# Optimization experiments

Hardware: AMD Instinct MI355X
Metric: run time of the kernel (lower is better)

Reference implementation:

```python
"""Hybrid decoder trunk (Hymba-style parallel head groups).

Each of DEPTH layers: pre-RMSNorm -> ONE combined input projection whose columns are
partitioned between two head groups that read the same normalised input:
  group A: sliding-window (128) grouped-query attention with learned per-head sinks
           (gpt-oss style) and full-head-dim rotary (theta 1e4), computed in banded blocks;
  group B: multi-head latent attention (DeepSeek-V3 style) with low-rank q / kv compression,
           RMSNorm on the latents and a decoupled shared rotary key, causal over all
           positions, swept in 128-query blocks.
Group outputs are RMS-normalised per group (learned gains), concatenated, and mapped by ONE
output projection; plain residual add; then pre-RMSNorm SwiGLU FFN with residual add.
16 learned meta tokens are prepended before layer 0 and dropped at the end; final RMSNorm.

Inputs: x (BATCH, SEQ, D_MODEL) float32 plus stacked per-layer parameters.
Output: (BATCH, SEQ, D_MODEL).
"""
import jax, jax.numpy as jnp
from jax import lax

D_MODEL = 1024
BATCH = 8
SEQ = 4096
DEPTH = 4

N_META = 16
BLOCK = 128
WINDOW = 128
ROPE_THETA = 10000.0
EPS = 1e-6
NEG = -1e30
SWA_HEADS = 8
SWA_KV_HEADS = 2
SWA_HEAD_DIM = 64
SWA_GROUP = SWA_HEADS // SWA_KV_HEADS
MLA_HEADS = 8
MLA_Q_RANK = 256
MLA_KV_RANK = 128
MLA_NOPE_DIM = 64
MLA_ROPE_DIM = 32
MLA_V_DIM = 64
MLA_QK_DIM = MLA_NOPE_DIM + MLA_ROPE_DIM
SWA_Q_W = SWA_HEADS * SWA_HEAD_DIM
SWA_KV_W = SWA_KV_HEADS * SWA_HEAD_DIM
MLA_OUT_W = MLA_HEADS * MLA_V_DIM
MIX_W = SWA_Q_W + MLA_OUT_W
IN_W = SWA_Q_W + 2 * SWA_KV_W + MLA_Q_RANK + MLA_KV_RANK + MLA_ROPE_DIM
D_FF = -(-8 * D_MODEL // (3 * 256)) * 256


def rmsnorm(x, g):
    xf = x.astype(jnp.float32)
    y = xf * lax.rsqrt(jnp.mean(xf * xf, axis=-1, keepdims=True) + EPS)
    return (y * g.astype(jnp.float32)).astype(x.dtype)


def rope(x, pos):
    d = x.shape[-1]
    inv = ROPE_THETA ** (-jnp.arange(0, d, 2, dtype=jnp.float32) / d)
    ang = pos[:, None] * inv[None, :]
    cos = jnp.cos(ang)[:, None, :]
    sin = jnp.sin(ang)[:, None, :]
    xf = x.astype(jnp.float32)
    x1, x2 = xf[..., : d // 2], xf[..., d // 2:]
    return jnp.concatenate([x1 * cos - x2 * sin, x2 * cos + x1 * sin], -1).astype(x.dtype)


def swa_sink_attention(q, k, v, sinks, key_valid):
    B, T, _, D = q.shape
    nb = T // BLOCK
    qb = q.reshape(B, nb, BLOCK, SWA_KV_HEADS, SWA_GROUP, D)
    kb = k.reshape(B, nb, BLOCK, SWA_KV_HEADS, D)
    vb = v.reshape(B, nb, BLOCK, SWA_KV_HEADS, D)
    prev = lambda a: jnp.concatenate([jnp.zeros_like(a[:, :1]), a[:, :-1]], axis=1)
    kw = jnp.concatenate([prev(kb), kb], axis=2)
    vw = jnp.concatenate([prev(vb), vb], axis=2)
    s = jnp.einsum("bnqhgd,bnkhd->bhgnqk", qb, kw,
                   preferred_element_type=jnp.float32) * (D ** -0.5)
    qpos = jnp.arange(T).reshape(nb, BLOCK)
    kpos = jnp.concatenate([qpos - BLOCK, qpos], axis=1)
    kv_ok = key_valid.reshape(nb, BLOCK)
    kv_ok = jnp.concatenate(
        [jnp.concatenate([jnp.zeros((1, BLOCK), bool), kv_ok[:-1]], 0), kv_ok], 1)
    diff = qpos[:, :, None] - kpos[:, None, :]
    mask = (diff >= 0) & (diff < WINDOW) & kv_ok[:, None, :]
    s = jnp.where(mask, s, NEG)
    sink = jnp.broadcast_to(
        sinks.astype(jnp.float32).reshape(SWA_KV_HEADS, SWA_GROUP)[None, :, :, None, None, None],
        s.shape[:-1] + (1,))
    p = jax.nn.softmax(jnp.concatenate([s, sink], axis=-1), axis=-1)[..., :-1]
    o = jnp.einsum("bhgnqk,bnkhd->bnqhgd", p.astype(v.dtype), vw)
    return o.reshape(B, T, SWA_HEADS * D)


def causal_block_attention(q, k, v, key_valid):
    B, T, H, dqk = q.shape
    nb = T // BLOCK
    scale = dqk ** -0.5
    qb = jnp.moveaxis(q.reshape(B, nb, BLOCK, H, dqk), 1, 0)
    kpos = jnp.arange(T)

    def one_block(args):
        qblk, i = args
        s = jnp.einsum("bqhd,bkhd->bhqk", qblk, k,
                       preferred_element_type=jnp.float32) * scale
        qpos = i * BLOCK + jnp.arange(BLOCK)
        mask = (kpos[None, :] <= qpos[:, None]) & key_valid[None, :]
        p = jax.nn.softmax(jnp.where(mask, s, NEG), axis=-1)
        return jnp.einsum("bhqk,bkhd->bqhd", p.astype(v.dtype), v)

    o = lax.map(one_block, (qb, jnp.arange(nb)))
    return jnp.moveaxis(o, 0, 1).reshape(B, T, H * v.shape[-1])


def setup_inputs(seed: int = 0) -> dict:
    key = jax.random.key(seed)
    ks = jax.random.split(key, 20)
    f32 = jnp.float32
    nrm = lambda k, shape, scale: jax.random.normal(k, shape, f32) * scale
    gain = lambda k, shape: 1.0 + 0.02 * jax.random.normal(k, shape, f32)
    return {
        "x": nrm(ks[0], (BATCH, SEQ, D_MODEL), 1.0),
        "meta_tokens": nrm(ks[1], (N_META, D_MODEL), 1.0),
        "attn_norm": gain(ks[2], (DEPTH, D_MODEL)),
        "w_in": nrm(ks[3], (DEPTH, D_MODEL, IN_W), D_MODEL ** -0.5),
        "q_norm": gain(ks[4], (DEPTH, MLA_Q_RANK)),
        "w_q_up": nrm(ks[5], (DEPTH, MLA_Q_RANK, MLA_HEADS * MLA_QK_DIM), MLA_Q_RANK ** -0.5),
        "kv_norm": gain(ks[6], (DEPTH, MLA_KV_RANK)),
        "w_kv_up": nrm(ks[7], (DEPTH, MLA_KV_RANK, MLA_HEADS * (MLA_NOPE_DIM + MLA_V_DIM)),
                        MLA_KV_RANK ** -0.5),
        "sinks": nrm(ks[8], (DEPTH, SWA_HEADS), 1.0),
        "out_norm_swa": gain(ks[9], (DEPTH, SWA_Q_W)),
        "out_norm_mla": gain(ks[10], (DEPTH, MLA_OUT_W)),
        "w_o": nrm(ks[11], (DEPTH, MIX_W, D_MODEL), MIX_W ** -0.5),
        "ffn_norm": gain(ks[12], (DEPTH, D_MODEL)),
        "w_gate": nrm(ks[13], (DEPTH, D_MODEL, D_FF), D_MODEL ** -0.5),
        "w_up": nrm(ks[14], (DEPTH, D_MODEL, D_FF), D_MODEL ** -0.5),
        "w_down": nrm(ks[15], (DEPTH, D_FF, D_MODEL), D_FF ** -0.5),
        "final_norm": gain(ks[16], (D_MODEL,)),
    }


def reference(x, meta_tokens, attn_norm, w_in, q_norm, w_q_up, kv_norm, w_kv_up, sinks,
              out_norm_swa, out_norm_mla, w_o, ffn_norm, w_gate, w_up, w_down, final_norm):
    B, S, D = x.shape
    front = (-N_META) % BLOCK
    back = (-S) % BLOCK
    T = front + N_META + S + back
    h = jnp.concatenate([
        jnp.zeros((B, front, D), x.dtype),
        jnp.broadcast_to(meta_tokens.astype(x.dtype)[None], (B, N_META, D)),
        x,
        jnp.zeros((B, back, D), x.dtype)], axis=1)
    idx = jnp.arange(T)
    key_valid = (idx >= front) & (idx < front + N_META + S)
    pos = (idx - front).astype(jnp.float32)

    o1 = SWA_Q_W
    o2 = o1 + SWA_KV_W
    o3 = o2 + SWA_KV_W
    o4 = o3 + MLA_Q_RANK
    o5 = o4 + MLA_KV_RANK
    for l in range(DEPTH):
        u = rmsnorm(h, attn_norm[l])
        proj = u @ w_in[l]
        q_a = rope(proj[..., :o1].reshape(B, T, SWA_HEADS, SWA_HEAD_DIM), pos)
        k_a = rope(proj[..., o1:o2].reshape(B, T, SWA_KV_HEADS, SWA_HEAD_DIM), pos)
        v_a = proj[..., o2:o3].reshape(B, T, SWA_KV_HEADS, SWA_HEAD_DIM)
        out_a = swa_sink_attention(q_a, k_a, v_a, sinks[l], key_valid)
        q_b = (rmsnorm(proj[..., o3:o4], q_norm[l]) @ w_q_up[l]).reshape(
            B, T, MLA_HEADS, MLA_QK_DIM)
        kv_b = (rmsnorm(proj[..., o4:o5], kv_norm[l]) @ w_kv_up[l]).reshape(
            B, T, MLA_HEADS, MLA_NOPE_DIM + MLA_V_DIM)
        k_rope = rope(proj[..., o5:][:, :, None, :], pos)
        q_full = jnp.concatenate(
            [q_b[..., :MLA_NOPE_DIM], rope(q_b[..., MLA_NOPE_DIM:], pos)], axis=-1)
        k_full = jnp.concatenate(
            [kv_b[..., :MLA_NOPE_DIM],
             jnp.broadcast_to(k_rope, (B, T, MLA_HEADS, MLA_ROPE_DIM))], axis=-1)
        v_b = kv_b[..., MLA_NOPE_DIM:]
        out_b = causal_block_attention(q_full, k_full, v_b, key_valid)
        mix = jnp.concatenate([rmsnorm(out_a, out_norm_swa[l]),
                               rmsnorm(out_b, out_norm_mla[l])], axis=-1)
        h = h + mix @ w_o[l]
        u = rmsnorm(h, ffn_norm[l])
        h = h + (jax.nn.silu(u @ w_gate[l]) * (u @ w_up[l])) @ w_down[l]

    h = rmsnorm(h, final_norm)
    start = front + N_META
    return h[:, start:start + S]
```

## Files before the change

### kernel.hip

```cpp
#include <hip/hip_runtime.h>
#include <hip/hip_cooperative_groups.h>
#include <cstdio>
#include <cstdint>
namespace cg = cooperative_groups;

constexpr int BATCH = 8, SEQ = 4096, DM = 1024, DEPTH = 4, NMETA = 16, FRONT = 112, TT = 4224;
constexpr int MROWS = BATCH * TT;
constexpr int INW = 1184, INP = 1280, DFF = 2816, GUP = 2 * DFF;
constexpr float RMS_EPS = 1e-6f;
constexpr float LOG2E = 1.4426950408889634f;
constexpr float LOG2_THETA = 13.287712379549449f;
constexpr float INV_2PI = 0.15915494309189535f;

namespace pg8 {
#define PG8_LAS __attribute__((address_space(3)))
typedef unsigned short bf16_t;
typedef short bf16x8 __attribute__((ext_vector_type(8)));
typedef float f32x4 __attribute__((ext_vector_type(4)));
typedef unsigned u32x4 __attribute__((ext_vector_type(4)));
constexpr int BM = 256, BK = 64, HALF = 128, HTB = HALF * BK * 2  , STAGE_BYTES = 8 * HTB, NXCD = 8, WGM = 8;

__host__ __device__ __forceinline__ int lds_byte(int r, int c) { const int st = (r >> 4) * 2 + (c >> 5), rr = r & 15, cc = c & 31, ob = rr * 64 + cc * 2; return st * 1024 + (ob ^ (((ob >> 9) & 1) << 5)); }
__host__ __device__ __forceinline__ void stage_rc(int b, int& R, int& C) { const int st = b / 1024, sb = b % 1024, swz = sb ^ (((sb >> 9) & 1) << 5); R = (st >> 1) * 16 + swz / 64; C = (st & 1) * 32 + (swz % 64) / 2; }
__host__ __device__ __forceinline__ int perm32(int rho) { const int n = rho >> 4, i = rho & 15; return 8 * (i >> 2) + 4 * n + (i & 3); }

struct Unit { int pm, pn; };
struct Gemm { const bf16_t* A; const bf16_t* Bt; int M, N, K; int apad; };

struct StaticOrder {
    int nM, nN, nwg, G, c;
    __host__ __device__ void init(int M, int N, int G_, int c_) { nM = M / BM; nN = N / BM; nwg = nM * nN; G = G_; c = c_; }
    __host__ __device__ bool next(int i, Unit& u) const {
        const long L = (long)i * G + c; if (L >= nwg) return false;
        int wgid = (int)L; { const int q = nwg / NXCD, r = nwg % NXCD, xcd = wgid % NXCD, off = wgid / NXCD; wgid = (xcd < r ? xcd * (q + 1) : r * (q + 1) + (xcd - r) * q) + off; }
        const int nig = WGM * nN, gid = wgid / nig, fm = gid * WGM, gsz = (nM - fm) < WGM ? (nM - fm) : WGM;
        u.pm = fm + ((wgid % nig) % gsz); u.pn = (wgid % nig) / gsz; return true;
    }
    __device__ __forceinline__ void a_ready(const Unit&) const {}
    __device__ __forceinline__ void done(const Unit&) const {}
};

__device__ __forceinline__ unsigned cvt_pk_bf16(float lo, float hi) { unsigned r; asm volatile("v_cvt_pk_bf16_f32 %0, %1, %2" : "=v"(r) : "v"(lo), "v"(hi)); return r; }

template <int NM, int NN> struct OrderCT {
    static_assert(NM % 8 == 0 || NM % 8 == 4, "last M group must be 8 or 4 tiles");
    int G, c;
    __device__ __forceinline__ void init(int G_, int c_) { G = G_; c = c_; }
    __device__ __forceinline__ bool next(int i, Unit& u) const {
        constexpr int nwg = NM * NN, q = nwg / NXCD, r = nwg % NXCD, nig = WGM * NN;
        const int L = i * G + c; if (L >= nwg) return false;
        const int xcd = L & (NXCD - 1), off = L >> 3;
        const int wgid = (xcd < r ? xcd * (q + 1) : r * (q + 1) + (xcd - r) * q) + off;
        const int gid = wgid / nig, rem = wgid - gid * nig, fm = gid * WGM;
        const int sh = (NM - fm) < WGM ? 2 : 3;
        u.pm = fm + (rem & ((1 << sh) - 1)); u.pn = rem >> sh; return true;
    }
    __device__ __forceinline__ void a_ready(const Unit&) const {}
    __device__ __forceinline__ void done(const Unit&) const {}
};
typedef unsigned u32x2 __attribute__((ext_vector_type(2)));
__device__ __forceinline__ void st_bf16x4(bf16_t* p, f32x4 v) { u32x2 w; w.x = cvt_pk_bf16(v[0], v[1]); w.y = cvt_pk_bf16(v[2], v[3]); *(u32x2*)p = w; }
__device__ __forceinline__ float sum16(const float* part, int row) {
    const f32x4* p = (const f32x4*)(part + (size_t)row * 16); const f32x4 a = p[0], b = p[1], c = p[2], d = p[3];
    return (((a.x + a.y) + (a.z + a.w)) + ((b.x + b.y) + (b.z + b.w))) + (((c.x + c.y) + (c.z + c.w)) + ((d.x + d.y) + (d.z + d.w)));
}
__device__ __forceinline__ float sum4(const float* part, int row) { const f32x4 a = *(const f32x4*)(part + (size_t)row * 4); return (a.x + a.y) + (a.z + a.w); }
__device__ __forceinline__ float rsq(float x) { return 1.0f / sqrtf(x); }
__device__ __forceinline__ float sq4(f32x4 v) { return (v[0] * v[0] + v[1] * v[1]) + (v[2] * v[2] + v[3] * v[3]); }
#define EPI_ROWS(ai, m) for (int ai = 0; ai < 2; ++ai) for (int m = 0; m < 4; ++m)
#define EPI_ROW(u, ai, m) ((u).pm * BM + (ai) * HALF + wr * 64 + (m) * 16 + fr)

__device__ __forceinline__ int prow_of(int m) { return m + (m >> 12) * 128 + 128; }
#define EPI_NB (META ? BATCH : 1)
#define EPI_PROW(row, b) (META ? (size_t)((b) * TT + FRONT + (row)) : (size_t)prow_of(row))
#define EPI_MAIN_LOOP(CALL) _Pragma("unroll") for (int ai = 0; ai < 2; ++ai) _Pragma("unroll") for (int m = 0; m < 4; ++m) { asm volatile("" ::: "memory"); const int row = EPI_ROW(u, ai, m); \
        const f32x4 a_[2][2] = {{acc[ai][0][m][0], acc[ai][0][m][1]}, {acc[ai][1][m][0], acc[ai][1][m][1]}}; CALL; }

template <bool META> struct EpiIn {
    static constexpr bool PERM = false, AFTER_DRAIN = false, MIDSCALE = false;
    const float* hss; bf16_t *qa, *ka, *va, *qlat, *kvlat, *kr; float *ssq_q, *ssq_kv;
    __device__ __forceinline__ void mid(f32x4 (&)[2][2][4][2], const Unit&, int, int, int, int) const {}
    __device__ __forceinline__ void row_epi(const f32x4 (&a)[2][2], int row, int pn, int wc, int fr, int fq) const {
        const float rs = rsq(sum16(hss, row) * (1.0f / DM) + RMS_EPS);
        if (pn <= 2) {
            const bool is_kr = (pn == 2 && wc == 2);
            if (pn == 2 && wc == 3) return;
            const float pos = META ? (float)row : (float)((row & 4095) + NMETA);
#pragma unroll
            for (int n = 0; n < 2; ++n) {
                if (is_kr && n == 1) continue;
                const f32x4 x1 = a[0][n] * rs, x2 = a[1][n] * rs; f32x4 o1, o2;
#pragma unroll
                for (int e = 0; e < 4; ++e) { const float inv = is_kr ? __builtin_amdgcn_exp2f(-(float)(4 * fq + e) * (LOG2_THETA / 16.0f)) : __builtin_amdgcn_exp2f(-(float)(16 * n + 4 * fq + e) * (LOG2_THETA / 32.0f));
                    const float ang = pos * inv; float rev = ang * INV_2PI; rev = rev - floorf(rev);
                    const float sn = __builtin_amdgcn_sinf(rev), cs = __builtin_amdgcn_cosf(rev); o1[e] = x1[e] * cs - x2[e] * sn; o2[e] = x2[e] * cs + x1[e] * sn; }
#pragma unroll
                for (int b = 0; b < EPI_NB; ++b) { const size_t pr = EPI_PROW(row, b); bf16_t* d; int half;
                    if (pn < 2) { d = qa + pr * 512 + (4 * pn + wc) * 64 + 16 * n + 4 * fq; half = 32; }
                    else if (!is_kr) { d = ka + pr * 128 + wc * 64 + 16 * n + 4 * fq; half = 32; }
                    else { d = kr + pr * 32 + 4 * fq; half = 16; }
                    st_bf16x4(d, o1); st_bf16x4(d + half, o2); }
            }
        } else if (pn == 3) {
            float ss = 0.f;
#pragma unroll
            for (int n = 0; n < 2; ++n) { const int c = 32 * wc + 16 * n + 4 * fq; const f32x4 v = a[0][n] * rs, w = a[1][n] * rs;
#pragma unroll
                for (int b = 0; b < EPI_NB; ++b) st_bf16x4(va + EPI_PROW(row, b) * 128 + c, v);
                st_bf16x4(kvlat + (size_t)row * 128 + c, w); ss += sq4(w); }
            ss += __shfl_xor(ss, 16); ss += __shfl_xor(ss, 32);
            if (fq == 0) ssq_kv[(size_t)row * 4 + wc] = ss;
        } else {
            float ss = 0.f;
#pragma unroll
            for (int bj = 0; bj < 2; ++bj)
#pragma unroll
                for (int n = 0; n < 2; ++n) { const int c = 128 * bj + 32 * wc + 16 * n + 4 * fq; const f32x4 v = a[bj][n] * rs; st_bf16x4(qlat + (size_t)row * 256 + c, v); ss += sq4(v); }
            ss += __shfl_xor(ss, 16); ss += __shfl_xor(ss, 32);
            if (fq == 0) ssq_q[(size_t)row * 4 + wc] = ss;
        }
    }
    __device__ __forceinline__ void operator()(const f32x4 (&acc)[2][2][4][2], const Unit& u, int wr, int wc, int fr, int fq) const { EPI_MAIN_LOOP(row_epi(a_, row, u.pn, wc, fr, fq)) }
};

template <bool META> struct EpiQup {
    static constexpr bool PERM = false, AFTER_DRAIN = false, MIDSCALE = false;
    const float* ssq_q; bf16_t* qm;
    __device__ __forceinline__ void mid(f32x4 (&)[2][2][4][2], const Unit&, int, int, int, int) const {}
    __device__ __forceinline__ void row_epi(const f32x4 (&a)[2][2], int row, int pn, int wc, int fr, int fq) const {
        const float rs = rsq(sum4(ssq_q, row) * (1.0f / 256.0f) + RMS_EPS);
        if (pn < 2) {
#pragma unroll
            for (int bj = 0; bj < 2; ++bj)
#pragma unroll
                for (int n = 0; n < 2; ++n) { const int head = 4 * pn + 2 * bj + (wc >> 1), d = 32 * (wc & 1) + 16 * n + 4 * fq; const f32x4 v = a[bj][n] * rs;
#pragma unroll
                    for (int b = 0; b < EPI_NB; ++b) st_bf16x4(qm + EPI_PROW(row, b) * 768 + head * 96 + d, v); }
        } else {
            const float pos = META ? (float)row : (float)((row & 4095) + NMETA);
#pragma unroll
            for (int n = 0; n < 2; ++n) { const int head = 2 * wc + n; const f32x4 x1 = a[0][n] * rs, x2 = a[1][n] * rs; f32x4 o1, o2;
#pragma unroll
                for (int e = 0; e < 4; ++e) { const float inv = __builtin_amdgcn_exp2f(-(float)(4 * fq + e) * (LOG2_THETA / 16.0f)); const float ang = pos * inv; float rev = ang * INV_2PI; rev = rev - floorf(rev);
                    const float sn = __builtin_amdgcn_sinf(rev), cs = __builtin_amdgcn_cosf(rev); o1[e] = x1[e] * cs - x2[e] * sn; o2[e] = x2[e] * cs + x1[e] * sn; }
#pragma unroll
                for (int b = 0; b < EPI_NB; ++b) { bf16_t* qrow = qm + EPI_PROW(row, b) * 768; st_bf16x4(qrow + head * 96 + 64 + 4 * fq, o1); st_bf16x4(qrow + head * 96 + 80 + 4 * fq, o2); } }
        }
    }
    __device__ __forceinline__ void operator()(const f32x4 (&acc)[2][2][4][2], const Unit& u, int wr, int wc, int fr, int fq) const { EPI_MAIN_LOOP(row_epi(a_, row, u.pn, wc, fr, fq)) }
};

template <bool META> struct EpiKvup {
    static constexpr bool PERM = false, AFTER_DRAIN = false, MIDSCALE = false;
    const float* ssq_kv; bf16_t *kn, *vb;
    __device__ __forceinline__ void mid(f32x4 (&)[2][2][4][2], const Unit&, int, int, int, int) const {}
    __device__ __forceinline__ void row_epi(const f32x4 (&a)[2][2], int row, int pn, int wc, int fr, int fq) const {
        bf16_t* dst = (pn < 2 ? kn : vb) + (pn & 1) * 256;
        const float rs = rsq(sum4(ssq_kv, row) * (1.0f / 128.0f) + RMS_EPS);
#pragma unroll
        for (int bj = 0; bj < 2; ++bj)
#pragma unroll
            for (int n = 0; n < 2; ++n) { const f32x4 v = a[bj][n] * rs;
#pragma unroll
                for (int b = 0; b < EPI_NB; ++b) st_bf16x4(dst + EPI_PROW(row, b) * 512 + 128 * bj + 32 * wc + 16 * n + 4 * fq, v); }
    }
    __device__ __forceinline__ void operator()(const f32x4 (&acc)[2][2][4][2], const Unit& u, int wr, int wc, int fr, int fq) const { EPI_MAIN_LOOP(row_epi(a_, row, u.pn, wc, fr, fq)) }
};

struct EpiResid {
    static constexpr bool PERM = false, AFTER_DRAIN = false;
    float* H; bf16_t* HB; float* hss_out; const float* ssq_o;
    __device__ __forceinline__ void resid_row(const f32x4 (&a)[2][2], int row, float rs, int pn, int wc, int fr, int fq) const {
        float ss = 0.f;
#pragma unroll
        for (int bj = 0; bj < 2; ++bj)
#pragma unroll
            for (int n = 0; n < 2; ++n) { const size_t off = (size_t)row * DM + pn * BM + 128 * bj + 32 * wc + 16 * n + 4 * fq;
                const u32x2 hw = *(const u32x2*)(HB + off); f32x4 hv; hv[0] = __builtin_bit_cast(float, hw.x << 16); hv[1] = __builtin_bit_cast(float, hw.x & 0xffff0000u); hv[2] = __builtin_bit_cast(float, hw.y << 16); hv[3] = __builtin_bit_cast(float, hw.y & 0xffff0000u);
                hv = hv + a[bj][n] * rs; st_bf16x4(HB + off, hv); ss += sq4(hv); }
        ss += __shfl_xor(ss, 16); ss += __shfl_xor(ss, 32);
        if (fq == 0) hss_out[(size_t)row * 16 + 4 * pn + wc] = ss;
    }
    __device__ __forceinline__ void two_scales(size_t prow, float& f, float& rb) const {
        const f32x4* p = (const f32x4*)(ssq_o + prow * 16); const f32x4 a = p[0], b = p[1], c = p[2], d = p[3];
        const float sa = ((a.x + a.y) + (a.z + a.w)) + ((b.x + b.y) + (b.z + b.w)), sb = ((c.x + c.y) + (c.z + c.w)) + ((d.x + d.y) + (d.z + d.w));
        const float va = sa * (1.0f / 512.0f) + RMS_EPS, vb = sb * (1.0f / 512.0f) + RMS_EPS; f = sqrtf(vb / va); rb = rsq(vb);
    }
};
template <bool META> struct EpiOut : EpiResid {
    static constexpr bool MIDSCALE = true;
    PG8_LAS unsigned char* xlds;
    __device__ __forceinline__ void prep(const Unit& u, int wid, int wr, int lane) const {
        PG8_LAS float* tab = (PG8_LAS float*)(xlds + wid * 1024);
#pragma unroll
        for (int j = 0; j < 2; ++j) { const int idx = lane + 64 * j; const int row = u.pm * BM + (idx >> 6) * HALF + wr * 64 + (idx & 63);
            float f, rb; two_scales((size_t)prow_of(row), f, rb); tab[2 * idx] = f; tab[2 * idx + 1] = rb; }
    }
    __device__ __forceinline__ void mid(f32x4 (&acc)[2][2][4][2], const Unit& u, int wr, int wc, int fr, int fq) const {
        const int wid = wr * 4 + wc; const PG8_LAS float* tab = (const PG8_LAS float*)(xlds + wid * 1024);
#pragma unroll
        for (int ai = 0; ai < 2; ++ai)
#pragma unroll
            for (int m = 0; m < 4; ++m) {
                const float f = tab[2 * (ai * 64 + m * 16 + fr)];
#pragma unroll
                for (int bj = 0; bj < 2; ++bj)
#pragma unroll
                    for (int n = 0; n < 2; ++n) acc[ai][bj][m][n] *= f;
            }
    }
    __device__ __forceinline__ void operator()(const f32x4 (&acc)[2][2][4][2], const Unit& u, int wr, int wc, int fr, int fq) const {
        const PG8_LAS float* tab = (const PG8_LAS float*)(xlds + (wr * 4 + wc) * 1024);
        EPI_MAIN_LOOP(resid_row(a_, row, tab[2 * (ai * 64 + m * 16 + fr) + 1], u.pn, wc, fr, fq))
    }
    __device__ __forceinline__ void mid_row(f32x4 (&a)[2][2], int row) const { float f, rb; two_scales((size_t)(FRONT + row), f, rb);
#pragma unroll
        for (int bj = 0; bj < 2; ++bj)
#pragma unroll
            for (int n = 0; n < 2; ++n) a[bj][n] *= f; }
    __device__ __forceinline__ void row_epi(const f32x4 (&a)[2][2], int row, int pn, int wc, int fr, int fq) const { float f, rb; two_scales((size_t)(FRONT + row), f, rb); resid_row(a, row, rb, pn, wc, fr, fq); }
};
template <bool META> struct EpiDown : EpiResid {
    static constexpr bool MIDSCALE = false;
    __device__ __forceinline__ void mid(f32x4 (&)[2][2][4][2], const Unit&, int, int, int, int) const {}
    __device__ __forceinline__ void row_epi(const f32x4 (&a)[2][2], int row, int pn, int wc, int fr, int fq) const { resid_row(a, row, 1.0f, pn, wc, fr, fq); }
    __device__ __forceinline__ void operator()(const f32x4 (&acc)[2][2][4][2], const Unit& u, int wr, int wc, int fr, int fq) const { EPI_MAIN_LOOP(resid_row(a_, row, 1.0f, u.pn, wc, fr, fq)) }
};

template <bool META> struct EpiGU {
    static constexpr bool PERM = false, AFTER_DRAIN = false, MIDSCALE = false;
    const float* hss; bf16_t* act;
    __device__ __forceinline__ void mid(f32x4 (&)[2][2][4][2], const Unit&, int, int, int, int) const {}
    __device__ __forceinline__ void row_epi(const f32x4 (&a)[2][2], int row, int pn, int wc, int fr, int fq) const {
        const float rs = rsq(sum16(hss, row) * (1.0f / DM) + RMS_EPS);
#pragma unroll
        for (int n = 0; n < 2; ++n) { const f32x4 g = a[0][n] * rs, up = a[1][n] * rs; f32x4 o;
#pragma unroll
            for (int e = 0; e < 4; ++e) o[e] = g[e] * up[e] * __builtin_amdgcn_rcpf(1.0f + __builtin_amdgcn_exp2f(-g[e] * LOG2E));
            st_bf16x4(act + (size_t)row * DFF + 128 * pn + 32 * wc + 16 * n + 4 * fq, o); }
    }
    __device__ __forceinline__ void operator()(const f32x4 (&acc)[2][2][4][2], const Unit& u, int wr, int wc, int fr, int fq) const { EPI_MAIN_LOOP(row_epi(a_, row, u.pn, wc, fr, fq)) }
};

template <int K, class Epi>
__device__ __forceinline__ void skinny_phase(PG8_LAS unsigned char* lds, const bf16_t* A16, const bf16_t* Bt, int NN, const Epi& E, int wg0) {
    int tid_ = threadIdx.x; asm volatile("" : "+v"(tid_));
    const int tid = tid_, lane = tid & 63, wid = __builtin_amdgcn_readfirstlane(tid >> 6), fr = lane & 15, fq = lane >> 4;
    constexpr int nk = K / 32, NJ = (nk + 7) / 8;
    const int G = (int)gridDim.x; int first = (int)blockIdx.x - wg0; if (first < 0) first += G;
    for (int task = first; task < 4 * NN; task += G) {
        const int pn = task >> 2, wc = task & 3;
        f32x4 a[2][2];
#pragma unroll
        for (int bj = 0; bj < 2; ++bj)
#pragma unroll
            for (int n = 0; n < 2; ++n) a[bj][n] = (f32x4){0.f, 0.f, 0.f, 0.f};
        bool scaled = false;
        const bf16_t* ap = A16 + (size_t)fr * K + 8 * fq;
        const bf16_t* bp = Bt + (size_t)(256 * pn + 32 * wc + fr) * K + 8 * fq;
#pragma unroll 4
        for (int j = 0; j < NJ; ++j) {
            const int it = wid + 8 * j; if (it >= nk) break;
            const int k0 = 32 * it;
            if constexpr (Epi::MIDSCALE) { if (!scaled && k0 >= (K >> 1)) { E.mid_row(a, fr); scaled = true; } }
            const bf16x8 av = *(const bf16x8*)(ap + k0);
#pragma unroll
            for (int bj = 0; bj < 2; ++bj)
#pragma unroll
                for (int n = 0; n < 2; ++n) { const bf16x8 bv = *(const bf16x8*)(bp + (size_t)(128 * bj + 16 * n) * K + k0);
                    a[bj][n] = __builtin_amdgcn_mfma_f32_16x16x32_bf16(bv, av, a[bj][n], 0, 0, 0); }
        }
        if constexpr (Epi::MIDSCALE) { if (!scaled) E.mid_row(a, fr); }
        PG8_LAS f32x4* red = (PG8_LAS f32x4*)lds;
#pragma unroll
        for (int bj = 0; bj < 2; ++bj)
#pragma unroll
            for (int n = 0; n < 2; ++n) red[(wid * 64 + lane) * 4 + bj * 2 + n] = a[bj][n];
        __syncthreads();
        if (wid == 0) {
#pragma unroll
            for (int w = 1; w < 8; ++w)
#pragma unroll
                for (int bj = 0; bj < 2; ++bj)
#pragma unroll
                    for (int n = 0; n < 2; ++n) a[bj][n] += red[(w * 64 + lane) * 4 + bj * 2 + n];
            E.row_epi(a, fr, pn, wc, fr, fq);
        }
        __syncthreads();
    }
}
template <class Epi, class Sched, bool ALIGN_EPI = false, bool SP2 = false>
__device__ __forceinline__ void gemm_phase(PG8_LAS unsigned char* lds, const Gemm g, const Sched& S, const Epi& E) {
    int tid_ = threadIdx.x; asm volatile("" : "+v"(tid_));
    const int tid = tid_, wid = __builtin_amdgcn_readfirstlane(tid >> 6), lane = tid & 63, wr = wid >> 2, wc = wid & 3, fr = lane & 15, fq = lane >> 4;
    int K_ = g.K; asm volatile("" : "+s"(K_)); const int K = K_, nt = K / BK;
    unsigned voffA[2], voffB[2];
#pragma unroll
    for (int i = 0; i < 2; ++i) { int R, C; stage_rc(tid * 16 + i * 8192, R, C); const int Rb = Epi::PERM ? ((R & ~31) + perm32(R & 31)) : R;
        voffA[i] = (unsigned)(R * K + C) * 2u; voffB[i] = (unsigned)(Rb * K + C) * 2u; }
    const size_t kstep = (size_t)(BK * 2);
    const size_t hstep = (size_t)HALF * K * 2;
    const size_t tstep = 2 * hstep;
    const unsigned ldsw = (unsigned)wid * 1024u;
    const int aoff = lds_byte(wr * 64 + fr, fq * 8), boff = lds_byte(wc * 32 + fr, fq * 8);
#define PG8_SA(b, h) (((b) * 2 + (h)) * HTB)
#define PG8_SB(b, h) ((4 + (b) * 2 + (h)) * HTB)
#define PG8_STAGE(bufoff, gbase, voff) do { _Pragma("unroll") for (int _i = 0; _i < 2; ++_i) \
        __builtin_amdgcn_global_load_lds((const unsigned*)((const char*)(gbase) + (voff)[_i]), (PG8_LAS unsigned*)(lds + (bufoff) + ldsw + _i * 8192), 16, 0, 0); } while (0)
#define PG8_LDA(dst, b, h) do { _Pragma("unroll") for (int m = 0; m < 4; ++m) _Pragma("unroll") for (int k = 0; k < 2; ++k) dst[m][k] = *(const PG8_LAS bf16x8*)(lds + PG8_SA(b, h) + aoff + m * 2048 + k * 1024); } while (0)
#define PG8_LDB(dst, b, h) do { _Pragma("unroll") for (int n = 0; n < 2; ++n) _Pragma("unroll") for (int k = 0; k < 2; ++k) dst[n][k] = *(const PG8_LAS bf16x8*)(lds + PG8_SB(b, h) + boff + n * 2048 + k * 1024); } while (0)
#define PG8_MMA(ai, bj, At, Bt) do { __builtin_amdgcn_s_setprio(1); _Pragma("unroll") for (int m = 0; m < 4; ++m) _Pragma("unroll") for (int n = 0; n < 2; ++n) _Pragma("unroll") for (int k = 0; k < 2; ++k) \
        acc[ai][bj][m][n] = __builtin_amdgcn_mfma_f32_16x16x32_bf16(Bt[n][k], At[m][k], acc[ai][bj][m][n], 0, 0, 0); __builtin_amdgcn_s_setprio(0); } while (0)
#define PG8_WAIT_V(n) asm volatile("s_waitcnt vmcnt(" #n ")" ::: "memory")
#define PG8_WAIT_L(n) asm volatile("s_waitcnt lgkmcnt(" #n ")" ::: "memory")
#define PG8_BAR __builtin_amdgcn_s_barrier()
#define PG8_SCHED __builtin_amdgcn_sched_barrier(0)
    Unit cur, nxt; int ui = 0;
    if (!S.next(0, cur)) return;
    f32x4 acc[2][2][4][2];
#pragma unroll
    for (int a = 0; a < 2; ++a)
#pragma unroll
        for (int b = 0; b < 2; ++b)
#pragma unroll
            for (int m = 0; m < 4; ++m)
#pragma unroll
                for (int n = 0; n < 2; ++n) acc[a][b][m][n] = (f32x4){0.f, 0.f, 0.f, 0.f};
    bf16x8 At[4][2], B0[2][2], B1[2][2];
    const char* cA = (const char*)g.A + (size_t)cur.pm * tstep + (g.apad ? (size_t)((cur.pm >> 4) * 128 + 128) * (size_t)K * 2 : (size_t)0); const char* cB = (const char*)g.Bt + (size_t)cur.pn * tstep;
    S.a_ready(cur);
    if constexpr (SP2) {
        PG8_STAGE(PG8_SB(0, 0), cB, voffB); PG8_STAGE(PG8_SB(0, 1), cB + hstep, voffB); PG8_STAGE(PG8_SA(0, 0), cA, voffA); PG8_STAGE(PG8_SA(0, 1), cA + hstep, voffA);
        if (wr == 1) PG8_BAR;
        PG8_WAIT_V(2); PG8_BAR;
        PG8_STAGE(PG8_SB(1, 0), cB + kstep, voffB); PG8_STAGE(PG8_SA(1, 0), cA + kstep, voffA); PG8_STAGE(PG8_SB(1, 1), cB + hstep + kstep, voffB);
        PG8_WAIT_V(6); PG8_BAR;
    } else {
        PG8_STAGE(PG8_SB(0, 0), cB, voffB); PG8_STAGE(PG8_SA(0, 0), cA, voffA); PG8_STAGE(PG8_SB(0, 1), cB + hstep, voffB); PG8_STAGE(PG8_SA(0, 1), cA + hstep, voffA);
        if (wr == 1) PG8_BAR;
        PG8_WAIT_V(4); PG8_BAR;
        PG8_STAGE(PG8_SB(1, 0), cB + kstep, voffB); PG8_STAGE(PG8_SA(1, 0), cA + kstep, voffA); PG8_STAGE(PG8_SB(1, 1), cB + hstep + kstep, voffB);
        PG8_WAIT_V(6); PG8_BAR;
    }
    for (;;) {
        const bool has_next = S.next(ui + 1, nxt);
        if constexpr (Epi::MIDSCALE) E.prep(cur, wid, wr, lane);
        const char* nA = has_next ? (const char*)g.A + (size_t)nxt.pm * tstep + (g.apad ? (size_t)((nxt.pm >> 4) * 128 + 128) * (size_t)K * 2 : (size_t)0) : cA; const char* nB = has_next ? (const char*)g.Bt + (size_t)nxt.pn * tstep : cB;
        for (int t = 0; t < nt; t += 2) {
            const bool last = (t == nt - 2);
            if constexpr (Epi::MIDSCALE) { if (t == (nt >> 1)) E.mid(acc, cur, wr, wc, fr, fq); }
            const char* a1 = cA + (size_t)(t + 1) * kstep;
            const char* a2 = last ? nA : cA + (size_t)(t + 2) * kstep; const char* b2 = last ? nB : cB + (size_t)(t + 2) * kstep;
            const char* a3 = a2 + kstep; const char* b3 = b2 + kstep;
            if (last && has_next) S.a_ready(nxt);
            if constexpr (SP2) {
            PG8_LDB(B0, 0, 0); PG8_LDB(B1, 0, 1); PG8_SCHED; PG8_LDA(At, 0, 0); PG8_STAGE(PG8_SA(1, 1), a1 + hstep, voffA);
            PG8_WAIT_V(8); PG8_WAIT_L(0); PG8_BAR; PG8_MMA(0, 0, At, B0); PG8_MMA(0, 1, At, B1); PG8_BAR; PG8_SCHED;
            PG8_LDA(At, 0, 1); PG8_STAGE(PG8_SB(0, 0), b2, voffB); PG8_STAGE(PG8_SB(0, 1), b2 + hstep, voffB); PG8_STAGE(PG8_SA(0, 0), a2, voffA);
            PG8_WAIT_V(8); PG8_WAIT_L(0); PG8_BAR; PG8_MMA(1, 0, At, B0); PG8_MMA(1, 1, At, B1); PG8_BAR; PG8_SCHED;
            PG8_LDB(B0, 1, 0); PG8_LDB(B1, 1, 1); PG8_SCHED; PG8_LDA(At, 1, 0); PG8_STAGE(PG8_SA(0, 1), a2 + hstep, voffA);
            PG8_WAIT_V(8); PG8_WAIT_L(0); PG8_BAR; PG8_MMA(0, 0, At, B0); PG8_MMA(0, 1, At, B1); PG8_BAR; PG8_SCHED;
            PG8_LDA(At, 1, 1); PG8_STAGE(PG8_SB(1, 0), b3, voffB); PG8_STAGE(PG8_SB(1, 1), b3 + hstep, voffB); PG8_STAGE(PG8_SA(1, 0), a3, voffA);
            PG8_WAIT_V(8); PG8_WAIT_L(0); PG8_BAR; PG8_MMA(1, 0, At, B0); PG8_MMA(1, 1, At, B1); PG8_BAR; PG8_SCHED;
            } else {
            PG8_LDB(B0, 0, 0); PG8_SCHED; PG8_LDA(At, 0, 0); PG8_STAGE(PG8_SA(1, 1), a1 + hstep, voffA);
            PG8_WAIT_L(8); PG8_BAR; PG8_WAIT_L(0); PG8_MMA(0, 0, At, B0); PG8_BAR; PG8_SCHED;
            PG8_LDB(B1, 0, 1); PG8_STAGE(PG8_SB(0, 0), b2, voffB);
            PG8_BAR; PG8_WAIT_L(0); PG8_MMA(0, 1, At, B1); PG8_BAR;
            PG8_LDA(At, 0, 1); PG8_STAGE(PG8_SA(0, 0), a2, voffA);
            PG8_BAR; PG8_WAIT_L(0); PG8_MMA(1, 0, At, B0); PG8_BAR; PG8_SCHED;
            PG8_STAGE(PG8_SB(0, 1), b2 + hstep, voffB);
            PG8_WAIT_V(6); PG8_BAR; PG8_MMA(1, 1, At, B1); PG8_BAR;
            PG8_LDB(B0, 1, 0); PG8_SCHED; PG8_LDA(At, 1, 0); PG8_STAGE(PG8_SA(0, 1), a2 + hstep, voffA);
            PG8_WAIT_L(8); PG8_BAR; PG8_WAIT_L(0); PG8_MMA(0, 0, At, B0); PG8_BAR; PG8_SCHED;
            PG8_LDB(B1, 1, 1); PG8_STAGE(PG8_SB(1, 0), b3, voffB);
            PG8_BAR; PG8_WAIT_L(0); PG8_MMA(0, 1, At, B1); PG8_BAR;
            PG8_LDA(At, 1, 1); PG8_STAGE(PG8_SA(1, 0), a3, voffA);
            PG8_BAR; PG8_WAIT_L(0); PG8_MMA(1, 0, At, B0); PG8_BAR; PG8_SCHED;
            PG8_STAGE(PG8_SB(1, 1), b3 + hstep, voffB);
            PG8_WAIT_V(6); PG8_BAR; PG8_MMA(1, 1, At, B1); PG8_BAR;
            }
        }
        if constexpr (ALIGN_EPI) { if (wr == 0) PG8_BAR; }
        if constexpr (!Epi::AFTER_DRAIN) { E(acc, cur, wr, wc, fr, fq); S.done(cur); }
        if (!has_next) break;
#pragma unroll
        for (int a = 0; a < 2; ++a)
#pragma unroll
            for (int b = 0; b < 2; ++b)
#pragma unroll
                for (int m = 0; m < 4; ++m)
#pragma unroll
                    for (int n = 0; n < 2; ++n) acc[a][b][m][n] = (f32x4){0.f, 0.f, 0.f, 0.f};
        cur = nxt; cA = nA; cB = nB; ++ui;
        if constexpr (ALIGN_EPI) { if (wr == 1) PG8_BAR; }
    }
    PG8_WAIT_V(0);
    if constexpr (!ALIGN_EPI) { if (wr == 0) PG8_BAR; }
    PG8_BAR;
    if constexpr (Epi::AFTER_DRAIN) { E.fused(acc, cur, wr, wc, fr, fq, lds, wid, lane); S.done(cur); }
#undef PG8_SA
#undef PG8_SB
#undef PG8_STAGE
#undef PG8_LDA
#undef PG8_LDB
#undef PG8_MMA
#undef PG8_WAIT_V
#undef PG8_WAIT_L
#undef PG8_BAR
#undef PG8_SCHED
}
}
namespace att {
#define ALAS __attribute__((address_space(3)))
typedef unsigned short bf16_t;
typedef short bf16x8 __attribute__((ext_vector_type(8)));
typedef short s16x4 __attribute__((ext_vector_type(4)));
typedef float f32x16 __attribute__((ext_vector_type(16)));
typedef unsigned u32x4 __attribute__((ext_vector_type(4)));
typedef float f32x2_t __attribute__((ext_vector_type(2))); typedef __bf16 bf16x2_t __attribute__((ext_vector_type(2)));
constexpr int KPMAX = 208, VP = 144, KSZ = 64 * KPMAX, VSZ = 64 * VP;
constexpr int OFF_V = 2 * KSZ, OFF_SCR = OFF_V + 2 * VSZ, OFF_Q = OFF_SCR + 8 * 256, LDS_BYTES = OFF_Q + 64;
constexpr float NEGF = -1e30f, THR = 6.0f;
__device__ __forceinline__ int crow(int r, int hi) { return (r & 3) + 8 * (r >> 2) + 4 * hi; }
__device__ __forceinline__ unsigned cvtpk(float lo, float hi) { f32x2_t v = {lo, hi}; bf16x2_t b = __builtin_convertvector(v, bf16x2_t); return __builtin_bit_cast(unsigned, b); }
__device__ __forceinline__ bf16x8 pack8(const f32x16& p, int s) { u32x4 w; w.x = cvtpk(p[8 * s], p[8 * s + 1]); w.y = cvtpk(p[8 * s + 2], p[8 * s + 3]); w.z = cvtpk(p[8 * s + 4], p[8 * s + 5]); w.w = cvtpk(p[8 * s + 6], p[8 * s + 7]); return __builtin_bit_cast(bf16x8, w); }
typedef short v4i16_t __attribute__((ext_vector_type(4)));
__device__ __forceinline__ s16x4 vtr(const ALAS unsigned char* p) { return __builtin_bit_cast(s16x4, __builtin_amdgcn_ds_read_tr16_b64_v4i16((ALAS v4i16_t*)p)); }
__device__ __forceinline__ unsigned short f2bf(float f) { unsigned u = __builtin_bit_cast(unsigned, f); return (unsigned short)((u + 0x7fffu + ((u >> 16) & 1u)) >> 16); }

template <int DQK, bool SWA>
__device__ __forceinline__ void attn_unit(ALAS unsigned char* lds, const bf16_t* Qp, int qpitch, const bf16_t* Kp, int kpitch, const bf16_t* Krp, const bf16_t* Vp, int vpitch,
                                          bf16_t* Op, float* ssq, float sink2, int b, int qb) {
    constexpr int KP = DQK * 2 + 16, NS = DQK / 16;
    int tid_ = threadIdx.x; asm volatile("" : "+v"(tid_));
    const int tid = tid_, lane = tid & 63, wid = __builtin_amdgcn_readfirstlane(tid >> 6), r = lane & 31, h = lane >> 5;
    const size_t rowbase = (size_t)b * TT;
    const int q0 = qb * 256, q0w = q0 + wid * 32;
    const bool wave_valid = q0w < TT;
    const int NT = (q0 + 256) / 64 < TT / 64 ? (q0 + 256) / 64 : TT / 64;
    int t0 = 1; if (SWA) { t0 = (q0 - 128) / 64; if (t0 < 1) t0 = 1; }
    ALAS float* scr = (ALAS float*)(lds + OFF_SCR + wid * 256);
    bf16x8 qf[NS];
    { const int qr = (q0w + r) < TT ? (q0w + r) : TT - 1; const bf16_t* qrow = Qp + (rowbase + qr) * (size_t)qpitch;
#pragma unroll
      for (int s = 0; s < NS; ++s) qf[s] = *(const bf16x8*)(qrow + 16 * s + 8 * h); }
    const int srow = tid >> 3, sch = tid & 7, rrow = (tid >> 2) & 63, rch = tid & 3;
    u32x4 kregA, vregA, rregA = {0u, 0u, 0u, 0u}, kregB, vregB, rregB = {0u, 0u, 0u, 0u};
#define AT_GLOAD(t, S) do { const size_t kr_ = rowbase + 64 * (t) + srow; kreg##S = *(const u32x4*)(Kp + kr_ * (size_t)kpitch + sch * 8); vreg##S = *(const u32x4*)(Vp + kr_ * (size_t)vpitch + sch * 8); \
        if (DQK == 96) { if (tid < 256) rreg##S = *(const u32x4*)(Krp + (rowbase + 64 * (t) + rrow) * 32 + rch * 8); } } while (0)
#define AT_LSTORE(buf, S) do { *(ALAS u32x4*)(lds + (buf) * KSZ + srow * KP + sch * 16) = kreg##S; *(ALAS u32x4*)(lds + OFF_V + (buf) * VSZ + srow * VP + sch * 16) = vreg##S; \
        if (DQK == 96) { if (tid < 256) *(ALAS u32x4*)(lds + (buf) * KSZ + rrow * KP + 128 + rch * 16) = rreg##S; } } while (0)
    AT_GLOAD(t0, A); AT_LSTORE(0, A);
    if (t0 + 1 < NT) AT_GLOAD(t0 + 1, A);
    __syncthreads();
    float mrun = SWA ? sink2 : NEGF, lrun = (SWA && h == 0) ? 1.0f : 0.0f;
    f32x16 o0, o1;
#pragma unroll
    for (int i = 0; i < 16; ++i) { o0[i] = 0.f; o1[i] = 0.f; }
    const int q = q0w + r;
#define AT_PV(P, rowoff) do { \
                { const s16x4 lo = vtr(vb_ + (rowoff) * VP), hi = vtr(vb_ + ((rowoff) + 8) * VP); const bf16x8 vf = __builtin_shufflevector(lo, hi, 0, 1, 2, 3, 4, 5, 6, 7); o0 = __builtin_amdgcn_mfma_f32_32x32x16_bf16(P, vf, o0, 0, 0, 0); } \
                { const s16x4 lo = vtr(vb_ + (rowoff) * VP + 64), hi = vtr(vb_ + ((rowoff) + 8) * VP + 64); const bf16x8 vf = __builtin_shufflevector(lo, hi, 0, 1, 2, 3, 4, 5, 6, 7); o1 = __builtin_amdgcn_mfma_f32_32x32x16_bf16(P, vf, o1, 0, 0, 0); } } while (0)
#define AT_STEP(t, LS, SS) do { \
        const int buf = (t - t0) & 1; \
        if (t + 2 < NT) AT_GLOAD(t + 2, LS); \
        const int kfirst = 64 * t; \
        bool active = wave_valid && (kfirst <= q0w + 31); \
        if (SWA) active = active && (kfirst + 63 >= q0w - 127); \
        if (active) { \
            f32x16 s0, s1; \
_Pragma("unroll") \
            for (int i = 0; i < 16; ++i) { s0[i] = 0.f; s1[i] = 0.f; } \
            const ALAS unsigned char* kb = lds + buf * KSZ + r * KP + h * 16; \
_Pragma("unroll") \
            for (int s = 0; s < NS; ++s) { const bf16x8 k0 = *(const ALAS bf16x8*)(kb + s * 32), k1 = *(const ALAS bf16x8*)(kb + 32 * KP + s * 32); \
                s0 = __builtin_amdgcn_mfma_f32_32x32x16_bf16(k0, qf[s], s0, 0, 0, 0); s1 = __builtin_amdgcn_mfma_f32_32x32x16_bf16(k1, qf[s], s1, 0, 0, 0); } \
            const bool need_mask = SWA || (t == 1) || (kfirst + 63 > q0w); \
            if (need_mask) { \
_Pragma("unroll") \
                for (int i = 0; i < 16; ++i) { const int key = kfirst + crow(i, h), key1 = key + 32; \
                    bool ok0 = (key <= q) && (key >= FRONT), ok1 = (key1 <= q) && (key1 >= FRONT); \
                    if (SWA) { ok0 = ok0 && (q - key < 128); ok1 = ok1 && (q - key1 < 128); } \
                    s0[i] = ok0 ? s0[i] : NEGF; s1[i] = ok1 ? s1[i] : NEGF; } \
            } \
            float rm = fmaxf(s0[0], s1[0]); \
_Pragma("unroll") \
            for (int i = 1; i < 16; ++i) rm = fmaxf(rm, fmaxf(s0[i], s1[i])); \
            rm = fmaxf(rm, __shfl_xor(rm, 32)); \
            if (__any(rm > mrun + THR)) { \
                const float mn = fmaxf(mrun, rm), f = __builtin_amdgcn_exp2f(mrun - mn); mrun = mn; lrun *= f; \
                if (h == 0) scr[r] = f; \
_Pragma("unroll") \
                for (int i = 0; i < 16; ++i) { const float fi = scr[crow(i, h)]; o0[i] *= fi; o1[i] *= fi; } \
            } \
            float ls = 0.f; \
_Pragma("unroll") \
            for (int i = 0; i < 16; ++i) { s0[i] = __builtin_amdgcn_exp2f(s0[i] - mrun); s1[i] = __builtin_amdgcn_exp2f(s1[i] - mrun); ls += s0[i] + s1[i]; } \
            lrun += ls; \
            const bf16x8 p0 = pack8(s0, 0), p1 = pack8(s0, 1), p2 = pack8(s1, 0), p3 = pack8(s1, 1); \
            const ALAS unsigned char* vb_ = lds + OFF_V + buf * VSZ + (4 * h + ((lane & 15) >> 2)) * VP + ((lane >> 4) & 1) * 32 + (lane & 3) * 8; \
            AT_PV(p0, 0); AT_PV(p1, 16); AT_PV(p2, 32); AT_PV(p3, 48); \
        } \
        if (t + 1 < NT) AT_LSTORE(buf ^ 1, SS); \
        __syncthreads(); \
    } while (0)
    {
        int t = t0;
        for (; t + 1 < NT; t += 2) { AT_STEP(t, B, A); const int t1 = t + 1; AT_STEP(t1, A, B); }
        if (t < NT) AT_STEP(t, B, A);
    }
#undef AT_STEP
#undef AT_PV
#undef AT_GLOAD
#undef AT_LSTORE
    if (wave_valid) {
        const float lt = lrun + __shfl_xor(lrun, 32);
        if (h == 0) scr[32 + r] = lt;
#pragma unroll
        for (int i = 0; i < 16; ++i) {
            const float li = scr[32 + crow(i, h)], inv = li > 0.f ? 1.0f / li : 0.f;
            const float a = o0[i] * inv, c = o1[i] * inv; const size_t row = rowbase + q0w + crow(i, h);
            Op[row * 1024 + r] = f2bf(a); Op[row * 1024 + 32 + r] = f2bf(c);
            float ss = a * a + c * c;
            ss += __shfl_xor(ss, 1); ss += __shfl_xor(ss, 2); ss += __shfl_xor(ss, 4); ss += __shfl_xor(ss, 8); ss += __shfl_xor(ss, 16);
            if (r == 0) ssq[row * 16] = ss;
        }
    }
    __syncthreads();
}
}
typedef unsigned short bf16;
#define LAS __attribute__((address_space(3)))
constexpr size_t MiB = 1u << 20;
constexpr int NWAVES = 8, NTHREADS = 512;
constexpr int LDS_BYTES = 147456;
static_assert(att::LDS_BYTES <= 131072, "attention LDS");
constexpr size_t WS_CTL = 0, CTL_BYTES = 65536;
constexpr size_t WS_H = 1 * MiB;
constexpr size_t WS_HB = WS_H + (size_t)MROWS * DM * 4;
constexpr size_t WS_W = WS_HB + (size_t)MROWS * DM * 2;
constexpr size_t WL_IN = 0, WL_Q = WL_IN + (size_t)INP * DM * 2, WL_KV = WL_Q + (size_t)768 * 256 * 2, WL_O = WL_KV + (size_t)1024 * 128 * 2,
                 WL_GU = WL_O + (size_t)DM * DM * 2, WL_D = WL_GU + (size_t)GUP * DM * 2, WL_END = WL_D + (size_t)DM * DFF * 2;
constexpr size_t WBUF = 22 * MiB;
static_assert(WL_END <= WBUF, "weight buffer");
constexpr size_t WS_PART = WS_W + 2 * WBUF;
constexpr size_t P_HSSA = 0, P_HSSB = P_HSSA + (size_t)MROWS * 64, P_SSQO = P_HSSB + (size_t)MROWS * 64, P_SSQQ = P_SSQO + (size_t)MROWS * 64, P_SSQKV = P_SSQQ + (size_t)MROWS * 16, P_END = P_SSQKV + (size_t)MROWS * 16;
constexpr size_t PM_H = (P_END + 255) & ~(size_t)255, PM_HB = PM_H + 16 * DM * 4, PM_HSSA = PM_HB + 16 * DM * 2, PM_HSSB = PM_HSSA + 1024, PM_SSQQ = PM_HSSB + 1024, PM_SSQKV = PM_SSQQ + 256,
                 PM_QLAT = PM_SSQKV + 256, PM_KVLAT = PM_QLAT + 16 * 256 * 2, PM_ACT = PM_KVLAT + 16 * 128 * 2, PM_END = PM_ACT + 16 * DFF * 2;
static_assert(PM_END <= 8 * MiB, "partials");
constexpr int MC = BATCH * SEQ;
constexpr size_t WS_R = WS_PART + 8 * MiB;
constexpr size_t R_QA = 0, R_KA = R_QA + (size_t)MROWS * 512 * 2, R_VA = R_KA + (size_t)MROWS * 128 * 2, R_QLAT = R_VA + (size_t)MROWS * 128 * 2, R_KVLAT = R_QLAT + (size_t)MROWS * 256 * 2,
                 R_KR = R_KVLAT + (size_t)MROWS * 128 * 2, R_QM = R_KR + (size_t)MROWS * 32 * 2, R_KN = R_QM + (size_t)MROWS * 768 * 2, R_VB = R_KN + (size_t)MROWS * 512 * 2,
                 R_O = R_VB + (size_t)MROWS * 512 * 2, R_END = R_O + (size_t)MROWS * 1024 * 2;
constexpr size_t R_ACT = 0;
static_assert((size_t)MROWS * DFF * 2 <= R_END, "act overlay");
constexpr size_t WS_END = WS_R + R_END;
static_assert(WS_END <= 512 * MiB, "workspace must fit 512 MiB");

struct Args {
    const float *x, *meta, *attn_norm, *w_in, *q_norm, *w_q_up, *kv_norm, *w_kv_up, *sinks, *out_norm_swa, *out_norm_mla, *w_o, *ffn_norm, *w_gate, *w_up, *w_down, *final_norm;
    float* out; unsigned char* ws; int ph_lo, ph_hi;
};

__device__ __forceinline__ unsigned f2bf_u(float f) { unsigned u = __builtin_bit_cast(unsigned, f); return (u + 0x7fffu + ((u >> 16) & 1u)) >> 16; }
__device__ __forceinline__ unsigned pk2(float lo, float hi) { return f2bf_u(lo) | (f2bf_u(hi) << 16); }
__device__ __forceinline__ float wave_sum(float v) {
#pragma unroll
    for (int o = 1; o < 64; o <<= 1) v += __shfl_xor(v, o);
    return v;
}

__device__ __forceinline__ int src_in(int np) { const int pn = np >> 8, bj = (np >> 7) & 1, o = np & 127;
    if (pn < 2) return (4 * pn + (o >> 5)) * 64 + (o & 31) + 32 * bj;
    if (pn == 2) { if (o < 64) return 512 + (o >> 5) * 64 + (o & 31) + 32 * bj; if (o < 80) return 1152 + (o - 64) + 16 * bj; return -1; }
    if (pn == 3) return bj ? 1024 + o : 640 + o;
    return 768 + 128 * bj + o; }
__device__ __forceinline__ int src_qup(int np) { const int pn = np >> 8, op = np & 255;
    if (pn < 2) return (4 * pn + (op >> 6)) * 96 + (op & 63);
    const int bj = op >> 7, o = op & 127; return (o >> 4) * 96 + 64 + (o & 15) + 16 * bj; }
__device__ __forceinline__ int src_kvup(int np) { const int pn = np >> 8, op = np & 255; return (4 * (pn & 1) + (op >> 6)) * 128 + (pn >= 2 ? 64 : 0) + (op & 63); }

template <int MODE>
__device__ __forceinline__ void conv_item(const float* W, const float* W2, const float* gain, const float* gain2, int K, int Nsrc, bf16* WT, LAS float* scr, int item, int nblk, int lane) {
    const int kb = item / nblk, nb = item % nblk, k0 = 64 * kb, n0 = 32 * nb;
    const int np = n0 + (lane & 31);
    int src; float cs = 1.0f; const float* Wp = W;
    if (MODE == 0) { src = src_in(np); if (np < 512) cs = 0.125f * LOG2E; }
    else if (MODE == 1) { src = src_qup(np); cs = 0.10206207261596577f * LOG2E; }
    else if (MODE == 2) src = src_kvup(np);
    else if (MODE == 4) { src = 128 * (np >> 8) + (np & 127); if ((np >> 7) & 1) Wp = W2; }
    else src = np;
#pragma unroll 8
    for (int i = 0; i < 32; ++i) { const int kk = 2 * i + (lane >> 5), k = k0 + kk;
        float g = 1.0f; if (MODE == 3) g = (k < 512) ? gain[k] : gain2[k - 512]; else if (MODE != 5) g = gain[k];
        scr[kk * 33 + (lane & 31)] = (src >= 0) ? Wp[(size_t)k * Nsrc + src] * g * cs : 0.0f; }
    asm volatile("s_waitcnt lgkmcnt(0)" ::: "memory");
    const int c = lane & 7;
#pragma unroll
    for (int j = 0; j < 4; ++j) { const int n = (lane >> 3) + 8 * j; const LAS float* s = scr + (8 * c) * 33 + n;
        pg8::u32x4 o; o.x = pk2(s[0 * 33], s[1 * 33]); o.y = pk2(s[2 * 33], s[3 * 33]); o.z = pk2(s[4 * 33], s[5 * 33]); o.w = pk2(s[6 * 33], s[7 * 33]);
        *(pg8::u32x4*)(WT + (size_t)(n0 + n) * K + k0 + 8 * c) = o; }
    asm volatile("s_waitcnt lgkmcnt(0)" ::: "memory");
}
__device__ __forceinline__ void conv_layer(const Args& a, int l, unsigned char* wbuf, LAS unsigned char* lds) {
    int tid_ = threadIdx.x; asm volatile("" : "+v"(tid_));
    const int lane = tid_ & 63, wave = tid_ >> 6;
    LAS float* scr = (LAS float*)(lds + wave * 16384);
    const int gw = blockIdx.x * NWAVES + wave, NGW = gridDim.x * NWAVES;
    constexpr int I0 = (DM / 64) * (INP / 32), I1 = (256 / 64) * (768 / 32), I2 = (128 / 64) * (1024 / 32), I3 = (DM / 64) * (DM / 32), I4 = (DM / 64) * (GUP / 32), I5 = (DFF / 64) * (DM / 32);
    constexpr int NIT = I0 + I1 + I2 + I3 + I4 + I5;
    for (int it = gw; it < NIT; it += NGW) {
        int r = it;
        if (r < I0) { conv_item<0>(a.w_in + (size_t)l * DM * INW, nullptr, a.attn_norm + l * DM, nullptr, DM, INW, (bf16*)(wbuf + WL_IN), scr, r, INP / 32, lane); continue; } r -= I0;
        if (r < I1) { conv_item<1>(a.w_q_up + (size_t)l * 256 * 768, nullptr, a.q_norm + l * 256, nullptr, 256, 768, (bf16*)(wbuf + WL_Q), scr, r, 768 / 32, lane); continue; } r -= I1;
        if (r < I2) { conv_item<2>(a.w_kv_up + (size_t)l * 128 * 1024, nullptr, a.kv_norm + l * 128, nullptr, 128, 1024, (bf16*)(wbuf + WL_KV), scr, r, 1024 / 32, lane); continue; } r -= I2;
        if (r < I3) { conv_item<3>(a.w_o + (size_t)l * DM * DM, nullptr, a.out_norm_swa + l * 512, a.out_norm_mla + l * 512, DM, DM, (bf16*)(wbuf + WL_O), scr, r, DM / 32, lane); continue; } r -= I3;
        if (r < I4) { conv_item<4>(a.w_gate + (size_t)l * DM * DFF, a.w_up + (size_t)l * DM * DFF, a.ffn_norm + l * DM, nullptr, DM, DFF, (bf16*)(wbuf + WL_GU), scr, r, GUP / 32, lane); continue; } r -= I4;
        conv_item<5>(a.w_down + (size_t)l * DFF * DM, nullptr, nullptr, nullptr, DFF, DM, (bf16*)(wbuf + WL_D), scr, r, DM / 32, lane);
    }
}

__device__ __forceinline__ void init_rows(const Args& a, unsigned char* ws) {
    const int lane = threadIdx.x & 63, wave = threadIdx.x >> 6; const int gw = blockIdx.x * NWAVES + wave, NGW = gridDim.x * NWAVES;
    for (int row = gw; row < MC + NMETA; row += NGW) {
        const bool meta = row >= MC; const int r = meta ? row - MC : row;
        const float* src = meta ? a.meta + (size_t)r * DM : a.x + (size_t)r * DM;
        float* H = (float*)(ws + (meta ? WS_PART + PM_H : WS_H)); bf16* HB = (bf16*)(ws + (meta ? WS_PART + PM_HB : WS_HB)); float* hss = (float*)(ws + WS_PART + (meta ? PM_HSSA : P_HSSA));
        pg8::f32x4 v[4]; float s = 0.f;
#pragma unroll
        for (int j = 0; j < 4; ++j) { v[j] = *((const pg8::f32x4*)src + lane + 64 * j); s += pg8::sq4(v[j]); }
        s = wave_sum(s);
#pragma unroll
        for (int j = 0; j < 4; ++j) { pg8::st_bf16x4(HB + (size_t)r * DM + 4 * (lane + 64 * j), v[j]); }
        if (lane < 16) hss[(size_t)r * 16 + lane] = (lane == 0) ? s : 0.f;
    }
}
__device__ __forceinline__ void final_rows(const Args& a, const bf16* HBf, const float* hss) {
    const int lane = threadIdx.x & 63, wave = threadIdx.x >> 6; const int gw = blockIdx.x * NWAVES + wave, NGW = gridDim.x * NWAVES;
    for (int o = gw; o < BATCH * SEQ; o += NGW) {
        const int row = o;
        const float rs = pg8::rsq(pg8::sum16(hss, row) * (1.0f / DM) + RMS_EPS);
#pragma unroll
        for (int j = 0; j < 4; ++j) { const pg8::u32x2 hw = *((const pg8::u32x2*)(HBf + (size_t)row * DM) + lane + 64 * j); pg8::f32x4 v; v[0] = __builtin_bit_cast(float, hw.x << 16); v[1] = __builtin_bit_cast(float, hw.x & 0xffff0000u); v[2] = __builtin_bit_cast(float, hw.y << 16); v[3] = __builtin_bit_cast(float, hw.y & 0xffff0000u);
            const pg8::f32x4 g = *((const pg8::f32x4*)a.final_norm + lane + 64 * j);
            *((pg8::f32x4*)(a.out + (size_t)o * DM) + lane + 64 * j) = v * rs * g; }
    }
}

constexpr int N_ATT_UNITS = 2 * 17 * 64;
__device__ __forceinline__ void attn_phase(const Args& a, int l, unsigned char* ws, LAS unsigned char* lds) {
    const int lq = l; l &= 3;
    unsigned char* R = ws + WS_R;
    const bf16 *QA = (const bf16*)(R + R_QA), *KA = (const bf16*)(R + R_KA), *VA = (const bf16*)(R + R_VA), *KR = (const bf16*)(R + R_KR), *QM = (const bf16*)(R + R_QM), *KN = (const bf16*)(R + R_KN), *VB = (const bf16*)(R + R_VB);
    bf16* O = (bf16*)(R + R_O); float* ssqO = (float*)(ws + WS_PART + P_SSQO);
    LAS int* qslot = (LAS int*)(lds + att::OFF_Q);
    const unsigned xcc = ((unsigned)__builtin_amdgcn_s_getreg((3 << 11) | 20) & 0xFu) & 7u;
    unsigned* ctr = (unsigned*)(ws + WS_CTL) + 64 * lq + 8 * 64 * (int)xcc;
    constexpr int PER_X = N_ATT_UNITS / 8;
    for (int pass = 0; pass < 8; ++pass) {
        const unsigned x = (xcc + (unsigned)pass) & 7u; unsigned* c = (unsigned*)(ws + WS_CTL) + 64 * lq + 8 * 64 * (int)x;
        for (;;) {
            if (threadIdx.x == 0) *qslot = (int)atomicAdd(c, 1u);
            __syncthreads();
            const int u = *qslot;
            __syncthreads();
            if (u >= PER_X) break;
            if (u < PER_X / 2) {
                const int bh = 8 * (u / 17) + (int)x, qb = 16 - u % 17, b = bh >> 3, hd = bh & 7;
                att::attn_unit<96, false>(lds, QM + hd * 96, 768, KN + hd * 64, 512, KR, VB + hd * 64, 512, O + 512 + hd * 64, ssqO + 8 + hd, 0.f, b, qb);
            } else {
                const int v = u - PER_X / 2; const int bh = 8 * (v / 17) + (int)x, qb = 16 - v % 17, b = bh >> 3, hq = bh & 7, kv = hq >> 2;
                att::attn_unit<64, true>(lds, QA + hq * 64, 512, KA + kv * 64, 128, nullptr, VA + kv * 64, 128, O + hq * 64, ssqO + hq, a.sinks[l * 8 + hq] * LOG2E, b, qb);
            }
        }
    }
    (void)ctr;
}

#define XB_TMO      128
#define XB_XCNT(j)  (256  + 64 * (j))
#define XB_XSUB(j)  (1280 + 64 * (j))
#define XB_XGEN(j)  (2304 + 64 * (j))
#define XB_TOP      3328
#define XB_TOPGEN   3392
#define XCD_BAR_WORDS 3456
#define XB_SPIN_CAP (1u << 18)

__device__ __forceinline__ unsigned xb_ld(unsigned* p)              { return __hip_atomic_load(p, __ATOMIC_RELAXED, __HIP_MEMORY_SCOPE_AGENT); }
__device__ __forceinline__ unsigned xb_add(unsigned* p, unsigned v) { return __hip_atomic_fetch_add(p, v, __ATOMIC_RELAXED, __HIP_MEMORY_SCOPE_AGENT); }
__device__ __forceinline__ unsigned xb_xcc_id() { return (unsigned)__builtin_amdgcn_s_getreg((3 << 11) | 20) & 0xFu; }
#define XB_SPIN(cond, bar) do { unsigned _sp = 0; while (cond) { __builtin_amdgcn_s_sleep(1); \
    if ((++_sp & 255u) == 0u) { if (xb_ld(&(bar)[XB_TMO])) break; if (_sp > XB_SPIN_CAP) { atomicAdd(&(bar)[XB_TMO], 1u); break; } } } } while (0)

struct XcdBarrier {
    unsigned* bar; unsigned x;
    volatile LAS unsigned* st;
};

__device__ __forceinline__ XcdBarrier xcd_barrier_post(unsigned* bar, volatile LAS unsigned* st) {
    XcdBarrier b; b.bar = bar; b.x = xb_xcc_id(); b.st = st;
    if (threadIdx.x == 0) (void)xb_add(&bar[XB_XCNT(b.x)], 1u);
    return b;
}
__device__ __forceinline__ void xcd_barrier_complete(unsigned* bar, unsigned x, unsigned& nloc, unsigned& nx) {
    const unsigned G = gridDim.x * gridDim.y * gridDim.z;
    unsigned sum, cnt, mine, sp = 0u;
    for (;;) {
        sum = 0u; cnt = 0u; mine = 0u;
#pragma unroll
        for (unsigned j = 0; j < 16; ++j) { const unsigned c = xb_ld(&bar[XB_XCNT(j)]); sum += c; cnt += (c > 0u) ? 1u : 0u; mine = (j == x) ? c : mine; }
        if (sum == G) break;
        __builtin_amdgcn_s_sleep(1);
        if ((++sp & 255u) == 0u) { if (xb_ld(&bar[XB_TMO])) break; if (sp > XB_SPIN_CAP) { atomicAdd(&bar[XB_TMO], 1u); break; } }
    }
    nloc = mine > 0u ? mine : 1u; nx = cnt > 0u ? cnt : 1u;
}

__device__ __forceinline__ void xcd_barrier(const XcdBarrier& b) {
    asm volatile("s_waitcnt vmcnt(0)" ::: "memory");
    __syncthreads();
    if (threadIdx.x == 0) {
        unsigned* bar = b.bar;
        __builtin_amdgcn_s_waitcnt(0);
        unsigned nloc = b.st[0], nx = b.st[1];
        if (nloc == 0u) { xcd_barrier_complete(bar, b.x, nloc, nx); b.st[0] = nloc; b.st[1] = nx; }
        const unsigned old = xb_add(&bar[XB_XSUB(b.x)], 1u);
        const unsigned gen = old / nloc;
        if (old + 1u == (gen + 1u) * nloc) {
            __builtin_amdgcn_fence(__ATOMIC_RELEASE, "agent");
            asm volatile("s_waitcnt vmcnt(0)" ::: "memory");
            const unsigned og = xb_add(&bar[XB_TOP], 1u);
            const unsigned tg = og / nx;
            if (og + 1u == (tg + 1u) * nx) xb_add(&bar[XB_TOPGEN], 1u);
            else XB_SPIN(xb_ld(&bar[XB_TOPGEN]) == tg, bar);
            __builtin_amdgcn_fence(__ATOMIC_ACQUIRE, "agent");
            xb_add(&bar[XB_XGEN(b.x)], 1u);
            asm volatile("s_waitcnt vmcnt(0)" ::: "memory");
        } else {
            XB_SPIN(xb_ld(&bar[XB_XGEN(b.x)]) == gen, bar);
            __builtin_amdgcn_fence(__ATOMIC_ACQUIRE, "agent");
            asm volatile("s_waitcnt vmcnt(0)" ::: "memory");
        }
    }
    __syncthreads();
}

constexpr int CW_BAR = 4096;
constexpr int XB_LDS_OFF = 131072 + 8192;
#ifndef PHM
#define PHM 255
#endif
#ifndef PROBE_DUP
#define PROBE_DUP 0
#endif
#ifndef PROBE_SYNC
#define PROBE_SYNC 0
#endif
__global__ void __launch_bounds__(NTHREADS, 2) fwd_megakernel(Args a) {
    extern __shared__ __attribute__((aligned(16))) unsigned char lds_raw[];
    LAS unsigned char* lds = (LAS unsigned char*)lds_raw;
    cg::grid_group grid = cg::this_grid();
    const int lo = a.ph_lo, hi = a.ph_hi;
    if (threadIdx.x < 2) ((LAS unsigned*)(lds + XB_LDS_OFF))[threadIdx.x] = 0u;
    __syncthreads();
    const XcdBarrier xbar = xcd_barrier_post((unsigned*)(a.ws + WS_CTL) + CW_BAR, (volatile LAS unsigned*)(lds + XB_LDS_OFF));
#define IN_PH(k) (lo <= (k) && (k) < hi)
#define SEAM(k) do { if (IN_PH(k) && IN_PH((k) + 1)) { if ((k) == 0) grid.sync(); else xcd_barrier(xbar); if (PROBE_SYNC) xcd_barrier(xbar); } } while (0)
#define WSL(w) unsigned char* w = a.ws; asm volatile("" : "+s"(w))
    if (IN_PH(0) && (PHM & 1)) { WSL(ws); init_rows(a, ws); conv_layer(a, 0, ws + WS_W, lds); __syncthreads(); }
    SEAM(0);
#pragma unroll 1
    for (int l = 0; l < DEPTH; ++l) {
        const int p = 1 + 6 * l;
        if (IN_PH(p) && (PHM & 2)) {
            { WSL(ws); unsigned char* R = ws + WS_R; unsigned char* wb = ws + WS_W + (size_t)(l & 1) * WBUF; unsigned char* pm_ = ws + WS_PART;
              pg8::EpiIn<true> E{(const float*)(pm_ + PM_HSSA), (bf16*)(R + R_QA), (bf16*)(R + R_KA), (bf16*)(R + R_VA), (bf16*)(pm_ + PM_QLAT), (bf16*)(pm_ + PM_KVLAT), (bf16*)(R + R_KR), (float*)(pm_ + PM_SSQQ), (float*)(pm_ + PM_SSQKV)};
              pg8::skinny_phase<DM>(lds, (const bf16*)(pm_ + PM_HB), (const bf16*)(wb + WL_IN), INP / 256, E, 128); }
            WSL(ws); unsigned char* R = ws + WS_R; unsigned char* wb = ws + WS_W + (size_t)(l & 1) * WBUF;
            pg8::Gemm g{(const bf16*)(ws + WS_HB), (const bf16*)(wb + WL_IN), MC, INP, DM, 0}; pg8::OrderCT<MC / 256, INP / 256> S; S.init((int)gridDim.x, (int)blockIdx.x);
            pg8::EpiIn<false> E{(const float*)(ws + WS_PART + P_HSSA), (bf16*)(R + R_QA), (bf16*)(R + R_KA), (bf16*)(R + R_VA), (bf16*)(R + R_QLAT), (bf16*)(R + R_KVLAT), (bf16*)(R + R_KR),
                         (float*)(ws + WS_PART + P_SSQQ), (float*)(ws + WS_PART + P_SSQKV)};
            pg8::gemm_phase<pg8::EpiIn<false>, pg8::OrderCT<MC / 256, INP / 256>, true, true>(lds, g, S, E);
            if (PROBE_DUP & 2) pg8::gemm_phase<pg8::EpiIn<false>, pg8::OrderCT<MC / 256, INP / 256>, true, true>(lds, g, S, E);
        }
        SEAM(p);
        if (IN_PH(p + 1) && (PHM & 4)) {
            { WSL(ws); unsigned char* R = ws + WS_R; unsigned char* wb = ws + WS_W + (size_t)(l & 1) * WBUF; unsigned char* pm_ = ws + WS_PART;
              pg8::EpiQup<true> E{(const float*)(pm_ + PM_SSQQ), (bf16*)(R + R_QM)}; pg8::skinny_phase<256>(lds, (const bf16*)(pm_ + PM_QLAT), (const bf16*)(wb + WL_Q), 3, E, 128); }
            { WSL(ws); unsigned char* R = ws + WS_R; unsigned char* wb = ws + WS_W + (size_t)(l & 1) * WBUF;
              pg8::Gemm g{(const bf16*)(R + R_QLAT), (const bf16*)(wb + WL_Q), MC, 768, 256, 0}; pg8::OrderCT<MC / 256, 3> S; S.init((int)gridDim.x, (int)blockIdx.x);
              pg8::EpiQup<false> E{(const float*)(ws + WS_PART + P_SSQQ), (bf16*)(R + R_QM)}; pg8::gemm_phase<pg8::EpiQup<false>, pg8::OrderCT<MC / 256, 3>, true, true>(lds, g, S, E); if (PROBE_DUP & 4) pg8::gemm_phase<pg8::EpiQup<false>, pg8::OrderCT<MC / 256, 3>, true, true>(lds, g, S, E); }
            { WSL(ws); unsigned char* R = ws + WS_R; unsigned char* wb = ws + WS_W + (size_t)(l & 1) * WBUF; unsigned char* pm_ = ws + WS_PART;
              pg8::EpiKvup<true> E{(const float*)(pm_ + PM_SSQKV), (bf16*)(R + R_KN), (bf16*)(R + R_VB)}; pg8::skinny_phase<128>(lds, (const bf16*)(pm_ + PM_KVLAT), (const bf16*)(wb + WL_KV), 4, E, 0); }
            { WSL(ws); unsigned char* R = ws + WS_R; unsigned char* wb = ws + WS_W + (size_t)(l & 1) * WBUF;
              pg8::Gemm g{(const bf16*)(R + R_KVLAT), (const bf16*)(wb + WL_KV), MC, 1024, 128, 0}; pg8::OrderCT<MC / 256, 4> S; S.init((int)gridDim.x, (int)blockIdx.x);
              pg8::EpiKvup<false> E{(const float*)(ws + WS_PART + P_SSQKV), (bf16*)(R + R_KN), (bf16*)(R + R_VB)}; pg8::gemm_phase<pg8::EpiKvup<false>, pg8::OrderCT<MC / 256, 4>, true, true>(lds, g, S, E); if (PROBE_DUP & 4) pg8::gemm_phase<pg8::EpiKvup<false>, pg8::OrderCT<MC / 256, 4>, true, true>(lds, g, S, E); }
        }
        SEAM(p + 1);
        if (IN_PH(p + 2) && (PHM & 8)) { WSL(ws); if (l + 1 < DEPTH) { conv_layer(a, l + 1, ws + WS_W + (size_t)((l + 1) & 1) * WBUF, lds); __syncthreads(); if (PROBE_DUP & 256) { conv_layer(a, l + 1, ws + WS_W + (size_t)((l + 1) & 1) * WBUF, lds); __syncthreads(); } } attn_phase(a, l, ws, lds); if (PROBE_DUP & 8) attn_phase(a, l + 4, ws, lds); }
        SEAM(p + 2);
        if (IN_PH(p + 3) && (PHM & 16)) {
            { WSL(ws); unsigned char* R = ws + WS_R; unsigned char* wb = ws + WS_W + (size_t)(l & 1) * WBUF; unsigned char* pm_ = ws + WS_PART;
              pg8::EpiOut<true> E; E.H = (float*)(pm_ + PM_H); E.HB = (bf16*)(pm_ + PM_HB); E.hss_out = (float*)(pm_ + PM_HSSB); E.ssq_o = (const float*)(pm_ + P_SSQO); E.xlds = lds;
              pg8::skinny_phase<DM>(lds, (const bf16*)(R + R_O) + (size_t)FRONT * 1024, (const bf16*)(wb + WL_O), 4, E, 0); }
            WSL(ws); unsigned char* R = ws + WS_R; unsigned char* wb = ws + WS_W + (size_t)(l & 1) * WBUF;
            pg8::Gemm g{(const bf16*)(R + R_O), (const bf16*)(wb + WL_O), MC, DM, DM, 1}; pg8::OrderCT<MC / 256, 4> S; S.init((int)gridDim.x, (int)blockIdx.x);
            pg8::EpiOut<false> E; E.H = (float*)(ws + WS_H); E.HB = (bf16*)(ws + WS_HB); E.hss_out = (float*)(ws + WS_PART + P_HSSB); E.ssq_o = (const float*)(ws + WS_PART + P_SSQO); E.xlds = lds + pg8::STAGE_BYTES;
            pg8::gemm_phase<pg8::EpiOut<false>, pg8::OrderCT<MC / 256, 4>, true, true>(lds, g, S, E);
        }
        SEAM(p + 3);
        if (IN_PH(p + 4) && (PHM & 32)) {
            { WSL(ws); unsigned char* wb = ws + WS_W + (size_t)(l & 1) * WBUF; unsigned char* pm_ = ws + WS_PART;
              pg8::EpiGU<true> E{(const float*)(pm_ + PM_HSSB), (bf16*)(pm_ + PM_ACT)}; pg8::skinny_phase<DM>(lds, (const bf16*)(pm_ + PM_HB), (const bf16*)(wb + WL_GU), GUP / 256, E, 0); }
            WSL(ws); unsigned char* R = ws + WS_R; unsigned char* wb = ws + WS_W + (size_t)(l & 1) * WBUF;
            pg8::Gemm g{(const bf16*)(ws + WS_HB), (const bf16*)(wb + WL_GU), MC, GUP, DM, 0}; pg8::OrderCT<MC / 256, GUP / 256> S; S.init((int)gridDim.x, (int)blockIdx.x);
            pg8::EpiGU<false> E{(const float*)(ws + WS_PART + P_HSSB), (bf16*)(R + R_ACT)};
            pg8::gemm_phase<pg8::EpiGU<false>, pg8::OrderCT<MC / 256, GUP / 256>, true, true>(lds, g, S, E);
        }
        SEAM(p + 4);
        if (IN_PH(p + 5) && (PHM & 64)) {
            { WSL(ws); unsigned char* wb = ws + WS_W + (size_t)(l & 1) * WBUF; unsigned char* pm_ = ws + WS_PART;
              pg8::EpiDown<true> E; E.H = (float*)(pm_ + PM_H); E.HB = (bf16*)(pm_ + PM_HB); E.hss_out = (float*)(pm_ + PM_HSSA); E.ssq_o = nullptr;
              pg8::skinny_phase<DFF>(lds, (const bf16*)(pm_ + PM_ACT), (const bf16*)(wb + WL_D), 4, E, 0); }
            WSL(ws); unsigned char* R = ws + WS_R; unsigned char* wb = ws + WS_W + (size_t)(l & 1) * WBUF;
            pg8::Gemm g{(const bf16*)(R + R_ACT), (const bf16*)(wb + WL_D), MC, DM, DFF, 0}; pg8::OrderCT<MC / 256, 4> S; S.init((int)gridDim.x, (int)blockIdx.x);
            pg8::EpiDown<false> E; E.H = (float*)(ws + WS_H); E.HB = (bf16*)(ws + WS_HB); E.hss_out = (float*)(ws + WS_PART + P_HSSA); E.ssq_o = nullptr;
            pg8::gemm_phase<pg8::EpiDown<false>, pg8::OrderCT<MC / 256, 4>, true, true>(lds, g, S, E);
        }
        SEAM(p + 5);
    }
    if (IN_PH(1 + 6 * DEPTH) && (PHM & 128)) { WSL(ws); final_rows(a, (const bf16*)(ws + WS_HB), (const float*)(ws + WS_PART + P_HSSA)); }
#undef IN_PH
#undef SEAM
#undef WSL
}
constexpr int N_PHASES = 2 + 6 * DEPTH;

#ifndef MK_SPLIT
#define MK_SPLIT 0
#endif
extern "C" void kernel_launch(void* const* d_in, const int* in_sizes, int n_in, void* d_out, int out_size, void* d_ws, size_t ws_size, hipStream_t stream) {
    static int grid = 0;
    if (grid == 0) {
        if (n_in != 17 || ws_size < WS_END) { fprintf(stderr, "kernel_launch: need 17 inputs and >= %zu bytes of workspace; got n_in %d, ws %zu\n", (size_t)WS_END, n_in, ws_size); grid = -1; return; }
        int dev = 0, cus = 0, per_cu = 0;
        hipGetDevice(&dev); hipDeviceGetAttribute(&cus, hipDeviceAttributeMultiprocessorCount, dev);
        if (hipFuncSetAttribute((const void*)fwd_megakernel, hipFuncAttributeMaxDynamicSharedMemorySize, LDS_BYTES) != hipSuccess) { fprintf(stderr, "kernel_launch: hipFuncSetAttribute failed\n"); grid = -1; return; }
        if (hipOccupancyMaxActiveBlocksPerMultiprocessor(&per_cu, (const void*)fwd_megakernel, NTHREADS, LDS_BYTES) != hipSuccess || per_cu < 1) { fprintf(stderr, "kernel_launch: occupancy query says %d\n", per_cu); per_cu = 1; }
        (void)hipGetLastError();
        grid = cus * 1;
    }
    if (grid < 0) return;
    hipMemsetAsync((char*)d_ws + WS_CTL, 0, CTL_BYTES, stream);
    Args a{};
    const float** f = (const float**)&a;
    for (int i = 0; i < 17; ++i) f[i] = (const float*)d_in[i];
    a.out = (float*)d_out; a.ws = (unsigned char*)d_ws;
#if MK_SPLIT
    for (int ph = 0; ph < N_PHASES; ++ph) { a.ph_lo = ph; a.ph_hi = ph + 1; hipLaunchKernelGGL(fwd_megakernel, dim3(grid), dim3(NTHREADS), LDS_BYTES, stream, a); }
#else
    a.ph_lo = 0; a.ph_hi = N_PHASES;
    void* args[] = {&a};
    hipError_t e = hipLaunchCooperativeKernel((const void*)fwd_megakernel, dim3(grid), dim3(NTHREADS), args, LDS_BYTES, stream);
    if (e != hipSuccess) fprintf(stderr, "cooperative launch failed: %s (grid %d)\n", hipGetErrorString(e), grid);
#endif
}
```

Baseline: 5.262 ms.

## Annotate global pointers, restructure attention inner loop scheduling, pad V LDS

Casts many global loads and stores to address_space(1) so the compiler emits global instructions instead of flat ones. In the attention block, all K fragments are loaded up front and separated from the MFMAs with sched_barrier. V transposed reads are hoisted ahead of the softmax, and the row max now uses v_max3 plus a permlane32 swap. The V LDS pitch is enlarged to change the bank mapping, and a probe flag for timing half of attention is added. The risks are extra register pressure from holding the K and V fragments and a larger LDS footprint.

```diff
diff --git a/kernel.hip b/kernel.hip
--- a/kernel.hip
+++ b/kernel.hip
@@ -59,12 +59,13 @@
     __device__ __forceinline__ void done(const Unit&) const {}
 };
 typedef unsigned u32x2 __attribute__((ext_vector_type(2)));
-__device__ __forceinline__ void st_bf16x4(bf16_t* p, f32x4 v) { u32x2 w; w.x = cvt_pk_bf16(v[0], v[1]); w.y = cvt_pk_bf16(v[2], v[3]); *(u32x2*)p = w; }
+#define PG8_GAS __attribute__((address_space(1)))
+__device__ __forceinline__ void st_bf16x4(bf16_t* p, f32x4 v) { u32x2 w; w.x = cvt_pk_bf16(v[0], v[1]); w.y = cvt_pk_bf16(v[2], v[3]); *(PG8_GAS u32x2*)p = w; }
 __device__ __forceinline__ float sum16(const float* part, int row) {
-    const f32x4* p = (const f32x4*)(part + (size_t)row * 16); const f32x4 a = p[0], b = p[1], c = p[2], d = p[3];
+    const PG8_GAS f32x4* p = (const PG8_GAS f32x4*)(part + (size_t)row * 16); const f32x4 a = p[0], b = p[1], c = p[2], d = p[3];
     return (((a.x + a.y) + (a.z + a.w)) + ((b.x + b.y) + (b.z + b.w))) + (((c.x + c.y) + (c.z + c.w)) + ((d.x + d.y) + (d.z + d.w)));
 }
-__device__ __forceinline__ float sum4(const float* part, int row) { const f32x4 a = *(const f32x4*)(part + (size_t)row * 4); return (a.x + a.y) + (a.z + a.w); }
+__device__ __forceinline__ float sum4(const float* part, int row) { const f32x4 a = *(const PG8_GAS f32x4*)(part + (size_t)row * 4); return (a.x + a.y) + (a.z + a.w); }
 __device__ __forceinline__ float rsq(float x) { return 1.0f / sqrtf(x); }
 __device__ __forceinline__ float sq4(f32x4 v) { return (v[0] * v[0] + v[1] * v[1]) + (v[2] * v[2] + v[3] * v[3]); }
 #define EPI_ROWS(ai, m) for (int ai = 0; ai < 2; ++ai) for (int m = 0; m < 4; ++m)
@@ -109,7 +110,7 @@
                 for (int b = 0; b < EPI_NB; ++b) st_bf16x4(va + EPI_PROW(row, b) * 128 + c, v);
                 st_bf16x4(kvlat + (size_t)row * 128 + c, w); ss += sq4(w); }
             ss += __shfl_xor(ss, 16); ss += __shfl_xor(ss, 32);
-            if (fq == 0) ssq_kv[(size_t)row * 4 + wc] = ss;
+            if (fq == 0) ((PG8_GAS float*)ssq_kv)[(size_t)row * 4 + wc] = ss;
         } else {
             float ss = 0.f;
 #pragma unroll
@@ -117,7 +118,7 @@
 #pragma unroll
                 for (int n = 0; n < 2; ++n) { const int c = 128 * bj + 32 * wc + 16 * n + 4 * fq; const f32x4 v = a[bj][n] * rs; st_bf16x4(qlat + (size_t)row * 256 + c, v); ss += sq4(v); }
             ss += __shfl_xor(ss, 16); ss += __shfl_xor(ss, 32);
-            if (fq == 0) ssq_q[(size_t)row * 4 + wc] = ss;
+            if (fq == 0) ((PG8_GAS float*)ssq_q)[(size_t)row * 4 + wc] = ss;
         }
     }
     __device__ __forceinline__ void operator()(const f32x4 (&acc)[2][2][4][2], const Unit& u, int wr, int wc, int fr, int fq) const { EPI_MAIN_LOOP(row_epi(a_, row, u.pn, wc, fr, fq)) }
@@ -176,13 +177,13 @@
         for (int bj = 0; bj < 2; ++bj)
 #pragma unroll
             for (int n = 0; n < 2; ++n) { const size_t off = (size_t)row * DM + pn * BM + 128 * bj + 32 * wc + 16 * n + 4 * fq;
-                const u32x2 hw = *(const u32x2*)(HB + off); f32x4 hv; hv[0] = __builtin_bit_cast(float, hw.x << 16); hv[1] = __builtin_bit_cast(float, hw.x & 0xffff0000u); hv[2] = __builtin_bit_cast(float, hw.y << 16); hv[3] = __builtin_bit_cast(float, hw.y & 0xffff0000u);
+                const u32x2 hw = *(const PG8_GAS u32x2*)(HB + off); f32x4 hv; hv[0] = __builtin_bit_cast(float, hw.x << 16); hv[1] = __builtin_bit_cast(float, hw.x & 0xffff0000u); hv[2] = __builtin_bit_cast(float, hw.y << 16); hv[3] = __builtin_bit_cast(float, hw.y & 0xffff0000u);
                 hv = hv + a[bj][n] * rs; st_bf16x4(HB + off, hv); ss += sq4(hv); }
         ss += __shfl_xor(ss, 16); ss += __shfl_xor(ss, 32);
-        if (fq == 0) hss_out[(size_t)row * 16 + 4 * pn + wc] = ss;
+        if (fq == 0) ((PG8_GAS float*)hss_out)[(size_t)row * 16 + 4 * pn + wc] = ss;
     }
     __device__ __forceinline__ void two_scales(size_t prow, float& f, float& rb) const {
-        const f32x4* p = (const f32x4*)(ssq_o + prow * 16); const f32x4 a = p[0], b = p[1], c = p[2], d = p[3];
+        const PG8_GAS f32x4* p = (const PG8_GAS f32x4*)(ssq_o + prow * 16); const f32x4 a = p[0], b = p[1], c = p[2], d = p[3];
         const float sa = ((a.x + a.y) + (a.z + a.w)) + ((b.x + b.y) + (b.z + b.w)), sb = ((c.x + c.y) + (c.z + c.w)) + ((d.x + d.y) + (d.z + d.w));
         const float va = sa * (1.0f / 512.0f) + RMS_EPS, vb = sb * (1.0f / 512.0f) + RMS_EPS; f = sqrtf(vb / va); rb = rsq(vb);
     }
@@ -263,11 +264,11 @@
             const int it = wid + 8 * j; if (it >= nk) break;
             const int k0 = 32 * it;
             if constexpr (Epi::MIDSCALE) { if (!scaled && k0 >= (K >> 1)) { E.mid_row(a, fr); scaled = true; } }
-            const bf16x8 av = *(const bf16x8*)(ap + k0);
+            const bf16x8 av = *(const PG8_GAS bf16x8*)(ap + k0);
 #pragma unroll
             for (int bj = 0; bj < 2; ++bj)
 #pragma unroll
-                for (int n = 0; n < 2; ++n) { const bf16x8 bv = *(const bf16x8*)(bp + (size_t)(128 * bj + 16 * n) * K + k0);
+                for (int n = 0; n < 2; ++n) { const bf16x8 bv = *(const PG8_GAS bf16x8*)(bp + (size_t)(128 * bj + 16 * n) * K + k0);
                     a[bj][n] = __builtin_amdgcn_mfma_f32_16x16x32_bf16(bv, av, a[bj][n], 0, 0, 0); }
         }
         if constexpr (Epi::MIDSCALE) { if (!scaled) E.mid_row(a, fr); }
@@ -413,19 +414,23 @@
 }
 namespace att {
 #define ALAS __attribute__((address_space(3)))
+#define AGAS __attribute__((address_space(1)))
 typedef unsigned short bf16_t;
 typedef short bf16x8 __attribute__((ext_vector_type(8)));
 typedef short s16x4 __attribute__((ext_vector_type(4)));
 typedef float f32x16 __attribute__((ext_vector_type(16)));
 typedef unsigned u32x4 __attribute__((ext_vector_type(4)));
 typedef float f32x2_t __attribute__((ext_vector_type(2))); typedef __bf16 bf16x2_t __attribute__((ext_vector_type(2)));
-constexpr int KPMAX = 208, VP = 144, KSZ = 64 * KPMAX, VSZ = 64 * VP;
+constexpr int KPMAX = 208, VP = 192, KSZ = 64 * KPMAX, VSZ = 64 * VP;
 constexpr int OFF_V = 2 * KSZ, OFF_SCR = OFF_V + 2 * VSZ, OFF_Q = OFF_SCR + 8 * 256, LDS_BYTES = OFF_Q + 64;
 constexpr float NEGF = -1e30f, THR = 6.0f;
 __device__ __forceinline__ int crow(int r, int hi) { return (r & 3) + 8 * (r >> 2) + 4 * hi; }
 __device__ __forceinline__ unsigned cvtpk(float lo, float hi) { f32x2_t v = {lo, hi}; bf16x2_t b = __builtin_convertvector(v, bf16x2_t); return __builtin_bit_cast(unsigned, b); }
 __device__ __forceinline__ bf16x8 pack8(const f32x16& p, int s) { u32x4 w; w.x = cvtpk(p[8 * s], p[8 * s + 1]); w.y = cvtpk(p[8 * s + 2], p[8 * s + 3]); w.z = cvtpk(p[8 * s + 4], p[8 * s + 5]); w.w = cvtpk(p[8 * s + 6], p[8 * s + 7]); return __builtin_bit_cast(bf16x8, w); }
 typedef short v4i16_t __attribute__((ext_vector_type(4)));
+__device__ __forceinline__ float max3f(float a, float b, float c) { float r; asm("v_max3_f32 %0, %1, %2, %3" : "=v"(r) : "v"(a), "v"(b), "v"(c)); return r; }
+__device__ __forceinline__ float max2f(float a, float b) { float r; asm("v_max_f32_e32 %0, %1, %2" : "=v"(r) : "v"(a), "v"(b)); return r; }
+__device__ __forceinline__ float xhalf_max(float m) { auto rr = __builtin_amdgcn_permlane32_swap(__float_as_uint(m), __float_as_uint(m), false, false); return max2f(__uint_as_float(rr[0]), __uint_as_float(rr[1])); }
 __device__ __forceinline__ s16x4 vtr(const ALAS unsigned char* p) { return __builtin_bit_cast(s16x4, __builtin_amdgcn_ds_read_tr16_b64_v4i16((ALAS v4i16_t*)p)); }
 __device__ __forceinline__ unsigned short f2bf(float f) { unsigned u = __builtin_bit_cast(unsigned, f); return (unsigned short)((u + 0x7fffu + ((u >> 16) & 1u)) >> 16); }
 
@@ -444,11 +449,11 @@
     bf16x8 qf[NS];
     { const int qr = (q0w + r) < TT ? (q0w + r) : TT - 1; const bf16_t* qrow = Qp + (rowbase + qr) * (size_t)qpitch;
 #pragma unroll
-      for (int s = 0; s < NS; ++s) qf[s] = *(const bf16x8*)(qrow + 16 * s + 8 * h); }
+      for (int s = 0; s < NS; ++s) qf[s] = *(const AGAS bf16x8*)(qrow + 16 * s + 8 * h); }
     const int srow = tid >> 3, sch = tid & 7, rrow = (tid >> 2) & 63, rch = tid & 3;
     u32x4 kregA, vregA, rregA = {0u, 0u, 0u, 0u}, kregB, vregB, rregB = {0u, 0u, 0u, 0u};
-#define AT_GLOAD(t, S) do { const size_t kr_ = rowbase + 64 * (t) + srow; kreg##S = *(const u32x4*)(Kp + kr_ * (size_t)kpitch + sch * 8); vreg##S = *(const u32x4*)(Vp + kr_ * (size_t)vpitch + sch * 8); \
-        if (DQK == 96) { if (tid < 256) rreg##S = *(const u32x4*)(Krp + (rowbase + 64 * (t) + rrow) * 32 + rch * 8); } } while (0)
+#define AT_GLOAD(t, S) do { const size_t kr_ = rowbase + 64 * (t) + srow; kreg##S = *(const AGAS u32x4*)(Kp + kr_ * (size_t)kpitch + sch * 8); vreg##S = *(const AGAS u32x4*)(Vp + kr_ * (size_t)vpitch + sch * 8); \
+        if (DQK == 96) { if (tid < 256) rreg##S = *(const AGAS u32x4*)(Krp + (rowbase + 64 * (t) + rrow) * 32 + rch * 8); } } while (0)
 #define AT_LSTORE(buf, S) do { *(ALAS u32x4*)(lds + (buf) * KSZ + srow * KP + sch * 16) = kreg##S; *(ALAS u32x4*)(lds + OFF_V + (buf) * VSZ + srow * VP + sch * 16) = vreg##S; \
         if (DQK == 96) { if (tid < 256) *(ALAS u32x4*)(lds + (buf) * KSZ + rrow * KP + 128 + rch * 16) = rreg##S; } } while (0)
     AT_GLOAD(t0, A); AT_LSTORE(0, A);
@@ -459,6 +464,7 @@
 #pragma unroll
     for (int i = 0; i < 16; ++i) { o0[i] = 0.f; o1[i] = 0.f; }
     const int q = q0w + r;
+#define AT_PVF(P, j) do { o0 = __builtin_amdgcn_mfma_f32_32x32x16_bf16(P, __builtin_shufflevector(vlo[2 * (j)], vhi[2 * (j)], 0, 1, 2, 3, 4, 5, 6, 7), o0, 0, 0, 0); o1 = __builtin_amdgcn_mfma_f32_32x32x16_bf16(P, __builtin_shufflevector(vlo[2 * (j) + 1], vhi[2 * (j) + 1], 0, 1, 2, 3, 4, 5, 6, 7), o1, 0, 0, 0); } while (0)
 #define AT_PV(P, rowoff) do { \
                 { const s16x4 lo = vtr(vb_ + (rowoff) * VP), hi = vtr(vb_ + ((rowoff) + 8) * VP); const bf16x8 vf = __builtin_shufflevector(lo, hi, 0, 1, 2, 3, 4, 5, 6, 7); o0 = __builtin_amdgcn_mfma_f32_32x32x16_bf16(P, vf, o0, 0, 0, 0); } \
                 { const s16x4 lo = vtr(vb_ + (rowoff) * VP + 64), hi = vtr(vb_ + ((rowoff) + 8) * VP + 64); const bf16x8 vf = __builtin_shufflevector(lo, hi, 0, 1, 2, 3, 4, 5, 6, 7); o1 = __builtin_amdgcn_mfma_f32_32x32x16_bf16(P, vf, o1, 0, 0, 0); } } while (0)
@@ -473,9 +479,18 @@
 _Pragma("unroll") \
             for (int i = 0; i < 16; ++i) { s0[i] = 0.f; s1[i] = 0.f; } \
             const ALAS unsigned char* kb = lds + buf * KSZ + r * KP + h * 16; \
+            bf16x8 kf[2 * NS]; \
 _Pragma("unroll") \
-            for (int s = 0; s < NS; ++s) { const bf16x8 k0 = *(const ALAS bf16x8*)(kb + s * 32), k1 = *(const ALAS bf16x8*)(kb + 32 * KP + s * 32); \
-                s0 = __builtin_amdgcn_mfma_f32_32x32x16_bf16(k0, qf[s], s0, 0, 0, 0); s1 = __builtin_amdgcn_mfma_f32_32x32x16_bf16(k1, qf[s], s1, 0, 0, 0); } \
+            for (int s = 0; s < NS; ++s) { kf[2 * s] = *(const ALAS bf16x8*)(kb + s * 32); kf[2 * s + 1] = *(const ALAS bf16x8*)(kb + 32 * KP + s * 32); } \
+            __builtin_amdgcn_sched_barrier(0); \
+_Pragma("unroll") \
+            for (int s = 0; s < NS; ++s) { s0 = __builtin_amdgcn_mfma_f32_32x32x16_bf16(kf[2 * s], qf[s], s0, 0, 0, 0); s1 = __builtin_amdgcn_mfma_f32_32x32x16_bf16(kf[2 * s + 1], qf[s], s1, 0, 0, 0); } \
+            __builtin_amdgcn_sched_barrier(0); \
+            const ALAS unsigned char* vb_ = lds + OFF_V + buf * VSZ + (4 * h + ((lane & 15) >> 2)) * VP + ((lane >> 4) & 1) * 32 + (lane & 3) * 8; \
+            s16x4 vlo[8], vhi[8]; \
+_Pragma("unroll") \
+            for (int j = 0; j < 4; ++j) { vlo[2 * j] = vtr(vb_ + (16 * j) * VP); vhi[2 * j] = vtr(vb_ + (16 * j + 8) * VP); vlo[2 * j + 1] = vtr(vb_ + (16 * j) * VP + 64); vhi[2 * j + 1] = vtr(vb_ + (16 * j + 8) * VP + 64); } \
+            __builtin_amdgcn_sched_barrier(0); \
             const bool need_mask = SWA || (t == 1) || (kfirst + 63 > q0w); \
             if (need_mask) { \
 _Pragma("unroll") \
@@ -484,10 +499,10 @@
                     if (SWA) { ok0 = ok0 && (q - key < 128); ok1 = ok1 && (q - key1 < 128); } \
                     s0[i] = ok0 ? s0[i] : NEGF; s1[i] = ok1 ? s1[i] : NEGF; } \
             } \
-            float rm = fmaxf(s0[0], s1[0]); \
+            float rm = max3f(s0[0], s0[1], s1[0]), rm2 = max3f(s0[2], s0[3], s1[1]); rm = max3f(rm, s1[2], s1[3]); \
 _Pragma("unroll") \
-            for (int i = 1; i < 16; ++i) rm = fmaxf(rm, fmaxf(s0[i], s1[i])); \
-            rm = fmaxf(rm, __shfl_xor(rm, 32)); \
+            for (int i = 4; i < 16; i += 4) { rm = max3f(rm, s0[i], s0[i + 1]); rm2 = max3f(rm2, s0[i + 2], s0[i + 3]); rm = max3f(rm, s1[i], s1[i + 1]); rm2 = max3f(rm2, s1[i + 2], s1[i + 3]); } \
+            rm = xhalf_max(max2f(rm, rm2)); \
             if (__any(rm > mrun + THR)) { \
                 const float mn = fmaxf(mrun, rm), f = __builtin_amdgcn_exp2f(mrun - mn); mrun = mn; lrun *= f; \
                 if (h == 0) scr[r] = f; \
@@ -499,8 +514,8 @@
             for (int i = 0; i < 16; ++i) { s0[i] = __builtin_amdgcn_exp2f(s0[i] - mrun); s1[i] = __builtin_amdgcn_exp2f(s1[i] - mrun); ls += s0[i] + s1[i]; } \
             lrun += ls; \
             const bf16x8 p0 = pack8(s0, 0), p1 = pack8(s0, 1), p2 = pack8(s1, 0), p3 = pack8(s1, 1); \
-            const ALAS unsigned char* vb_ = lds + OFF_V + buf * VSZ + (4 * h + ((lane & 15) >> 2)) * VP + ((lane >> 4) & 1) * 32 + (lane & 3) * 8; \
-            AT_PV(p0, 0); AT_PV(p1, 16); AT_PV(p2, 32); AT_PV(p3, 48); \
+            __builtin_amdgcn_sched_barrier(0); \
+            AT_PVF(p0, 0); AT_PVF(p1, 1); AT_PVF(p2, 2); AT_PVF(p3, 3); \
         } \
         if (t + 1 < NT) AT_LSTORE(buf ^ 1, SS); \
         __syncthreads(); \
@@ -521,10 +536,10 @@
         for (int i = 0; i < 16; ++i) {
             const float li = scr[32 + crow(i, h)], inv = li > 0.f ? 1.0f / li : 0.f;
             const float a = o0[i] * inv, c = o1[i] * inv; const size_t row = rowbase + q0w + crow(i, h);
-            Op[row * 1024 + r] = f2bf(a); Op[row * 1024 + 32 + r] = f2bf(c);
+            ((AGAS bf16_t*)Op)[row * 1024 + r] = f2bf(a); ((AGAS bf16_t*)Op)[row * 1024 + 32 + r] = f2bf(c);
             float ss = a * a + c * c;
             ss += __shfl_xor(ss, 1); ss += __shfl_xor(ss, 2); ss += __shfl_xor(ss, 4); ss += __shfl_xor(ss, 8); ss += __shfl_xor(ss, 16);
-            if (r == 0) ssq[row * 16] = ss;
+            if (r == 0) ((AGAS float*)ssq)[row * 16] = ss;
         }
     }
     __syncthreads();
@@ -532,6 +547,7 @@
 }
 typedef unsigned short bf16;
 #define LAS __attribute__((address_space(3)))
+#define GAS __attribute__((address_space(1)))
 constexpr size_t MiB = 1u << 20;
 constexpr int NWAVES = 8, NTHREADS = 512;
 constexpr int LDS_BYTES = 147456;
@@ -594,14 +610,14 @@
     else src = np;
 #pragma unroll 8
     for (int i = 0; i < 32; ++i) { const int kk = 2 * i + (lane >> 5), k = k0 + kk;
-        float g = 1.0f; if (MODE == 3) g = (k < 512) ? gain[k] : gain2[k - 512]; else if (MODE != 5) g = gain[k];
-        scr[kk * 33 + (lane & 31)] = (src >= 0) ? Wp[(size_t)k * Nsrc + src] * g * cs : 0.0f; }
+        float g = 1.0f; if (MODE == 3) g = (k < 512) ? ((const GAS float*)gain)[k] : ((const GAS float*)gain2)[k - 512]; else if (MODE != 5) g = ((const GAS float*)gain)[k];
+        scr[kk * 33 + (lane & 31)] = (src >= 0) ? ((const GAS float*)Wp)[(size_t)k * Nsrc + src] * g * cs : 0.0f; }
     asm volatile("s_waitcnt lgkmcnt(0)" ::: "memory");
     const int c = lane & 7;
 #pragma unroll
     for (int j = 0; j < 4; ++j) { const int n = (lane >> 3) + 8 * j; const LAS float* s = scr + (8 * c) * 33 + n;
         pg8::u32x4 o; o.x = pk2(s[0 * 33], s[1 * 33]); o.y = pk2(s[2 * 33], s[3 * 33]); o.z = pk2(s[4 * 33], s[5 * 33]); o.w = pk2(s[6 * 33], s[7 * 33]);
-        *(pg8::u32x4*)(WT + (size_t)(n0 + n) * K + k0 + 8 * c) = o; }
+        *(GAS pg8::u32x4*)(WT + (size_t)(n0 + n) * K + k0 + 8 * c) = o; }
     asm volatile("s_waitcnt lgkmcnt(0)" ::: "memory");
 }
 __device__ __forceinline__ void conv_layer(const Args& a, int l, unsigned char* wbuf, LAS unsigned char* lds) {
@@ -630,11 +646,11 @@
         float* H = (float*)(ws + (meta ? WS_PART + PM_H : WS_H)); bf16* HB = (bf16*)(ws + (meta ? WS_PART + PM_HB : WS_HB)); float* hss = (float*)(ws + WS_PART + (meta ? PM_HSSA : P_HSSA));
         pg8::f32x4 v[4]; float s = 0.f;
 #pragma unroll
-        for (int j = 0; j < 4; ++j) { v[j] = *((const pg8::f32x4*)src + lane + 64 * j); s += pg8::sq4(v[j]); }
+        for (int j = 0; j < 4; ++j) { v[j] = *((const GAS pg8::f32x4*)src + lane + 64 * j); s += pg8::sq4(v[j]); }
         s = wave_sum(s);
 #pragma unroll
         for (int j = 0; j < 4; ++j) { pg8::st_bf16x4(HB + (size_t)r * DM + 4 * (lane + 64 * j), v[j]); }
-        if (lane < 16) hss[(size_t)r * 16 + lane] = (lane == 0) ? s : 0.f;
+        if (lane < 16) ((GAS float*)hss)[(size_t)r * 16 + lane] = (lane == 0) ? s : 0.f;
     }
 }
 __device__ __forceinline__ void final_rows(const Args& a, const bf16* HBf, const float* hss) {
@@ -643,14 +659,14 @@
         const int row = o;
         const float rs = pg8::rsq(pg8::sum16(hss, row) * (1.0f / DM) + RMS_EPS);
 #pragma unroll
-        for (int j = 0; j < 4; ++j) { const pg8::u32x2 hw = *((const pg8::u32x2*)(HBf + (size_t)row * DM) + lane + 64 * j); pg8::f32x4 v; v[0] = __builtin_bit_cast(float, hw.x << 16); v[1] = __builtin_bit_cast(float, hw.x & 0xffff0000u); v[2] = __builtin_bit_cast(float, hw.y << 16); v[3] = __builtin_bit_cast(float, hw.y & 0xffff0000u);
-            const pg8::f32x4 g = *((const pg8::f32x4*)a.final_norm + lane + 64 * j);
-            *((pg8::f32x4*)(a.out + (size_t)o * DM) + lane + 64 * j) = v * rs * g; }
+        for (int j = 0; j < 4; ++j) { const pg8::u32x2 hw = *((const GAS pg8::u32x2*)(HBf + (size_t)row * DM) + lane + 64 * j); pg8::f32x4 v; v[0] = __builtin_bit_cast(float, hw.x << 16); v[1] = __builtin_bit_cast(float, hw.x & 0xffff0000u); v[2] = __builtin_bit_cast(float, hw.y << 16); v[3] = __builtin_bit_cast(float, hw.y & 0xffff0000u);
+            const pg8::f32x4 g = *((const GAS pg8::f32x4*)a.final_norm + lane + 64 * j);
+            *((GAS pg8::f32x4*)(a.out + (size_t)o * DM) + lane + 64 * j) = v * rs * g; }
     }
 }
 
 constexpr int N_ATT_UNITS = 2 * 17 * 64;
-__device__ __forceinline__ void attn_phase(const Args& a, int l, unsigned char* ws, LAS unsigned char* lds) {
+__device__ __forceinline__ void attn_phase(const Args& a, int l, unsigned char* ws, LAS unsigned char* lds, int mode = 0) {
     const int lq = l; l &= 3;
     unsigned char* R = ws + WS_R;
     const bf16 *QA = (const bf16*)(R + R_QA), *KA = (const bf16*)(R + R_KA), *VA = (const bf16*)(R + R_VA), *KR = (const bf16*)(R + R_KR), *QM = (const bf16*)(R + R_QM), *KN = (const bf16*)(R + R_KN), *VB = (const bf16*)(R + R_VB);
@@ -666,7 +682,7 @@
             __syncthreads();
             const int u = *qslot;
             __syncthreads();
-            if (u >= PER_X) break;
+            if (u >= (mode == 1 ? PER_X / 2 : PER_X)) break;
             if (u < PER_X / 2) {
                 const int bh = 8 * (u / 17) + (int)x, qb = 16 - u % 17, b = bh >> 3, hd = bh & 7;
                 att::attn_unit<96, false>(lds, QM + hd * 96, 768, KN + hd * 64, 512, KR, VB + hd * 64, 512, O + 512 + hd * 64, ssqO + 8 + hd, 0.f, b, qb);
@@ -799,7 +815,7 @@
               pg8::EpiKvup<false> E{(const float*)(ws + WS_PART + P_SSQKV), (bf16*)(R + R_KN), (bf16*)(R + R_VB)}; pg8::gemm_phase<pg8::EpiKvup<false>, pg8::OrderCT<MC / 256, 4>, true, true>(lds, g, S, E); if (PROBE_DUP & 4) pg8::gemm_phase<pg8::EpiKvup<false>, pg8::OrderCT<MC / 256, 4>, true, true>(lds, g, S, E); }
         }
         SEAM(p + 1);
-        if (IN_PH(p + 2) && (PHM & 8)) { WSL(ws); if (l + 1 < DEPTH) { conv_layer(a, l + 1, ws + WS_W + (size_t)((l + 1) & 1) * WBUF, lds); __syncthreads(); if (PROBE_DUP & 256) { conv_layer(a, l + 1, ws + WS_W + (size_t)((l + 1) & 1) * WBUF, lds); __syncthreads(); } } attn_phase(a, l, ws, lds); if (PROBE_DUP & 8) attn_phase(a, l + 4, ws, lds); }
+        if (IN_PH(p + 2) && (PHM & 8)) { WSL(ws); if (l + 1 < DEPTH) { conv_layer(a, l + 1, ws + WS_W + (size_t)((l + 1) & 1) * WBUF, lds); __syncthreads(); if (PROBE_DUP & 256) { conv_layer(a, l + 1, ws + WS_W + (size_t)((l + 1) & 1) * WBUF, lds); __syncthreads(); } } attn_phase(a, l, ws, lds); if (PROBE_DUP & 8) attn_phase(a, l + 4, ws, lds); if (PROBE_DUP & 1024) attn_phase(a, l + 4, ws, lds, 1); }
         SEAM(p + 2);
         if (IN_PH(p + 3) && (PHM & 16)) {
             { WSL(ws); unsigned char* R = ws + WS_R; unsigned char* wb = ws + WS_W + (size_t)(l & 1) * WBUF; unsigned char* pm_ = ws + WS_PART;
```

Result: faster. 5.152 ms (-2.1%).
